# Kernel tuning notes

Measured on AMD Instinct MI355X. Metric: run time of the kernel, lower is better.

Reference implementation:

```python
"""Hybrid decoder layer: macaron SwiGLU pair around a Griffin-style gated parallel merge of two token mixers.

Input  x: (BATCH, SEQ, D_MODEL) float32.
Output y: (BATCH, SEQ, D_MODEL).
Per layer:
  x = x + 0.5 * SwiGLU_1(RMSNorm(x))
  u = RMSNorm(x); one combined input projection u @ w_in, whose columns are partitioned into
      NSA queries | NSA K/V (compressed, selected, window) | NSA branch gates | FoX q,k,v | FoX forget logits | 2 merge gates
  A = NSA(u)   (compressed-block + gathered top-k selected blocks + sliding window, gated; T5 relative bias; QK-norm)
  B = FoX(u)   (softmax attention with cumulative log-forget-gate bias, 128-query blocks; QK-norm)
  x = x + w_out( sigmoid(g_A) * (A @ w_o_nsa) + sigmoid(g_B) * (B @ w_o_fox) )
  x = x + 0.5 * SwiGLU_2(RMSNorm(x))
"""
import math
import jax, jax.numpy as jnp
from jax import lax
import numpy as np

D_MODEL = 1024
BATCH = 16
SEQ = 2048
DEPTH = 1

HEAD_DIM = 64
NSA_HEADS = 8
NSA_KV_GROUPS = 2
NSA_Q_PER_GROUP = NSA_HEADS // NSA_KV_GROUPS
CMP_BLOCK = 32
CMP_STRIDE = 16
CMP_HIDDEN = 128
SLC_BLOCK = 64
SLC_TOPK = 8
WINDOW = 512
FOX_HEADS = 8
Q_BLOCK = 128
D_FF = 2816
N_BUCKETS = 32
MAX_DISTANCE = 128
RMS_EPS = 1e-6
NEG_INF = -1.0e30
FORCE_BONUS = 1.0e4

NSA_W = NSA_HEADS * HEAD_DIM
NSA_KV_W = NSA_KV_GROUPS * HEAD_DIM
FOX_W = FOX_HEADS * HEAD_DIM
IN_SPLITS = (NSA_W, NSA_KV_W, NSA_KV_W, NSA_KV_W, NSA_KV_W, NSA_KV_W, NSA_KV_W, 3 * NSA_HEADS,
             FOX_W, FOX_W, FOX_W, FOX_HEADS, 2 * D_MODEL)
D_IN = sum(IN_SPLITS)


def _rms(x, g):
    xf = x.astype(jnp.float32)
    y = xf * lax.rsqrt(jnp.mean(xf * xf, axis=-1, keepdims=True) + RMS_EPS)
    return (y * g.astype(jnp.float32)).astype(x.dtype)


def _swiglu(x, w_up, w_down):
    gate, up = jnp.split(x @ w_up, 2, axis=-1)
    return (jax.nn.silu(gate) * up) @ w_down


def _t5_bucket(dist):
    n = jnp.maximum(dist, 0)
    max_exact = N_BUCKETS // 2
    nf = jnp.maximum(n, 1).astype(jnp.float32)
    large = max_exact + (jnp.log(nf / max_exact) / math.log(MAX_DISTANCE / max_exact)
                         * (N_BUCKETS - max_exact)).astype(jnp.int32)
    large = jnp.minimum(large, N_BUCKETS - 1)
    return jnp.where(n < max_exact, n, large)


def _masked_softmax(logits, mask):
    p = jax.nn.softmax(jnp.where(mask, logits, NEG_INF), axis=-1)
    return p * mask


def _compress(kv, pos, w1, w2):
    B, S, G, dh = kv.shape
    nc = (S - CMP_BLOCK) // CMP_STRIDE + 1
    idx = np.arange(nc)[:, None] * CMP_STRIDE + np.arange(CMP_BLOCK)[None, :]
    blocks = kv[:, idx] + pos[None, None, :, None, :]
    blocks = blocks.transpose(0, 3, 1, 2, 4).reshape(B, G, nc, CMP_BLOCK * dh)
    return jax.nn.silu(blocks @ w1) @ w2


def _hybrid_layer(x, ffn1_norm, ffn1_w_up, ffn1_w_down, mix_norm, w_in, b_forget, nsa_q_gain, nsa_k_gain,
                  fox_q_gain, fox_k_gain, cmp_pos_k, cmp_pos_v, cmp_k_w1, cmp_k_w2, cmp_v_w1, cmp_v_w2,
                  w_o_nsa, w_o_fox, w_out, ffn2_norm, ffn2_w_up, ffn2_w_down, rel_bias_table):
    B, S, D = x.shape
    G, R, H, dh, HB = NSA_KV_GROUPS, NSA_Q_PER_GROUP, NSA_HEADS, HEAD_DIM, FOX_HEADS
    nq = S // Q_BLOCK
    scale = 1.0 / math.sqrt(dh)
    f32 = jnp.float32
    t_pos = jnp.arange(S)
    starts = jnp.arange(nq) * Q_BLOCK

    x = x + 0.5 * _swiglu(_rms(x, ffn1_norm), ffn1_w_up, ffn1_w_down)

    u = _rms(x, mix_norm)
    split_pts = np.cumsum(np.array(IN_SPLITS))[:-1].tolist()
    qa, kc, vc, ks, vs, kw, vw, ga, qb, kb, vb, fb, gm = jnp.split(u @ w_in, split_pts, axis=-1)

    qa = _rms(qa.reshape(B, S, H, dh), nsa_q_gain) * scale
    qa = qa.reshape(B, S, G, R, dh).transpose(0, 2, 3, 1, 4)
    kc = _rms(_compress(kc.reshape(B, S, G, dh), cmp_pos_k, cmp_k_w1, cmp_k_w2), nsa_k_gain[0])
    vc = _compress(vc.reshape(B, S, G, dh), cmp_pos_v, cmp_v_w1, cmp_v_w2)
    ks = _rms(ks.reshape(B, S, G, dh), nsa_k_gain[1]).transpose(0, 2, 1, 3)
    vs = vs.reshape(B, S, G, dh).transpose(0, 2, 1, 3)
    kw = _rms(kw.reshape(B, S, G, dh), nsa_k_gain[2]).transpose(0, 2, 1, 3)
    vw = vw.reshape(B, S, G, dh).transpose(0, 2, 1, 3)

    dist_bias = rel_bias_table[_t5_bucket(t_pos)].T.reshape(G, R, S).astype(f32)

    nc = kc.shape[2]
    cmp_end = jnp.arange(nc) * CMP_STRIDE + CMP_BLOCK - 1
    dist_c = t_pos[:, None] - cmp_end[None, :]
    logit_c = (jnp.einsum('bgrsd,bgcd->bgrsc', qa, kc).astype(f32)
               + dist_bias[:, :, jnp.clip(dist_c, 0, S - 1)])
    p_c = _masked_softmax(logit_c, dist_c >= 0)
    o_cmp = jnp.einsum('bgrsc,bgcd->bgrsd', p_c.astype(vc.dtype), vc)

    ns = S // SLC_BLOCK
    ci = np.arange(nc)[:, None] * CMP_STRIDE
    sj = np.arange(ns)[None, :] * SLC_BLOCK
    overlap = ((ci <= sj + SLC_BLOCK - 1) & (ci + CMP_BLOCK - 1 >= sj)).astype(np.float32)
    imp = jnp.einsum('bgrsc,cj->bgsj', p_c, jnp.asarray(overlap))
    cur = t_pos // SLC_BLOCK
    blk = jnp.arange(ns)
    forced = (blk[None, :] == 0) | (blk[None, :] == cur[:, None]) | (blk[None, :] == cur[:, None] - 1)
    imp = jnp.where(blk[None, :] <= cur[:, None], imp + FORCE_BONUS * forced, NEG_INF)
    n_sel = min(SLC_TOPK, ns)
    _, sel_idx = lax.top_k(imp, n_sel)

    ks_blk = ks.reshape(B, G, ns, SLC_BLOCK, dh)
    vs_blk = vs.reshape(B, G, ns, SLC_BLOCK, dh)
    kw_pad = jnp.pad(kw, ((0, 0), (0, 0), (WINDOW, 0), (0, 0)))
    vw_pad = jnp.pad(vw, ((0, 0), (0, 0), (WINDOW, 0), (0, 0)))
    q_chunks = qa.reshape(B, G, R, nq, Q_BLOCK, dh).transpose(3, 0, 1, 2, 4, 5)
    idx_chunks = sel_idx.reshape(B, G, nq, Q_BLOCK, n_sel).transpose(2, 0, 1, 3, 4)
    bi = jnp.arange(B)[:, None, None, None]
    gi = jnp.arange(G)[None, :, None, None]
    n_keys = n_sel * SLC_BLOCK

    def nsa_block(args):
        q, idx, start = args
        t = start + jnp.arange(Q_BLOCK)
        k_sel = ks_blk[bi, gi, idx]
        v_sel = vs_blk[bi, gi, idx]
        tok = idx[..., None] * SLC_BLOCK + jnp.arange(SLC_BLOCK)
        dist = t[None, None, :, None, None] - tok
        bias = jax.vmap(lambda tab, d: tab[:, d], in_axes=(0, 1), out_axes=0)(
            dist_bias, jnp.clip(dist, 0, S - 1))
        bias = bias.transpose(2, 0, 1, 3, 4, 5)
        logit = jnp.einsum('bgrtd,bgtnld->bgrtnl', q, k_sel).astype(f32) + bias
        logit = logit.reshape(B, G, R, Q_BLOCK, n_keys)
        mask = (dist >= 0).reshape(B, G, 1, Q_BLOCK, n_keys)
        p = _masked_softmax(logit, mask)
        o_s = jnp.einsum('bgrtk,bgtkd->bgrtd', p.astype(v_sel.dtype),
                         v_sel.reshape(B, G, Q_BLOCK, n_keys, dh))
        k_win = lax.dynamic_slice_in_dim(kw_pad, start, WINDOW + Q_BLOCK, axis=2)
        v_win = lax.dynamic_slice_in_dim(vw_pad, start, WINDOW + Q_BLOCK, axis=2)
        s_pos = start - WINDOW + jnp.arange(WINDOW + Q_BLOCK)
        dist_w = t[:, None] - s_pos[None, :]
        mask_w = (dist_w >= 0) & (dist_w < WINDOW) & (s_pos[None, :] >= 0)
        logit_w = (jnp.einsum('bgrtd,bgsd->bgrts', q, k_win).astype(f32)
                   + dist_bias[:, :, jnp.clip(dist_w, 0, S - 1)])
        p_w = _masked_softmax(logit_w, mask_w)
        o_w = jnp.einsum('bgrts,bgsd->bgrtd', p_w.astype(v_win.dtype), v_win)
        return o_s, o_w

    o_slc, o_win = lax.map(nsa_block, (q_chunks, idx_chunks, starts))
    o_slc = o_slc.transpose(1, 0, 4, 2, 3, 5).reshape(B, S, H, dh)
    o_win = o_win.transpose(1, 0, 4, 2, 3, 5).reshape(B, S, H, dh)
    o_cmp = o_cmp.transpose(0, 3, 1, 2, 4).reshape(B, S, H, dh)
    g_nsa = jax.nn.sigmoid(ga).reshape(B, S, 3, H)[..., None]
    o_nsa = (g_nsa[:, :, 0] * o_cmp + g_nsa[:, :, 1] * o_slc + g_nsa[:, :, 2] * o_win).reshape(B, S, NSA_W)

    qb = (_rms(qb.reshape(B, S, HB, dh), fox_q_gain) * scale).transpose(0, 2, 1, 3)
    kb = _rms(kb.reshape(B, S, HB, dh), fox_k_gain).transpose(0, 2, 1, 3)
    vb = vb.reshape(B, S, HB, dh).transpose(0, 2, 1, 3)
    log_f = jax.nn.log_sigmoid((fb + b_forget).astype(f32))
    cum = jnp.cumsum(log_f, axis=1).transpose(0, 2, 1)
    qb_chunks = qb.reshape(B, HB, nq, Q_BLOCK, dh).transpose(2, 0, 1, 3, 4)
    cum_chunks = cum.reshape(B, HB, nq, Q_BLOCK).transpose(2, 0, 1, 3)

    def fox_block(args):
        q, cq, start = args
        t = start + jnp.arange(Q_BLOCK)
        logit = (jnp.einsum('bhtd,bhsd->bhts', q, kb).astype(f32)
                 + cq[..., None] - cum[:, :, None, :])
        p = _masked_softmax(logit, t_pos[None, :] <= t[:, None])
        return jnp.einsum('bhts,bhsd->bhtd', p.astype(vb.dtype), vb)

    o_fox = lax.map(fox_block, (qb_chunks, cum_chunks, starts))
    o_fox = o_fox.transpose(1, 0, 3, 2, 4).reshape(B, S, FOX_W)

    gate_a, gate_b = jnp.split(jax.nn.sigmoid(gm), 2, axis=-1)
    merged = gate_a * (o_nsa @ w_o_nsa) + gate_b * (o_fox @ w_o_fox)
    x = x + merged @ w_out

    x = x + 0.5 * _swiglu(_rms(x, ffn2_norm), ffn2_w_up, ffn2_w_down)
    return x


def setup_inputs(seed: int = 0) -> dict:
    key = jax.random.key(seed)
    ks = jax.random.split(key, 24)
    f32 = jnp.float32
    L = DEPTH

    def nrm(k, shape, fan_in):
        return jax.random.normal(k, shape, f32) * (fan_in ** -0.5)

    def gain(k, shape):
        return 1.0 + 0.1 * jax.random.normal(k, shape, f32)

    return {
        'x': jax.random.normal(ks[0], (BATCH, SEQ, D_MODEL), f32),
        'ffn1_norm': gain(ks[1], (L, D_MODEL)),
        'ffn1_w_up': nrm(ks[2], (L, D_MODEL, 2 * D_FF), D_MODEL),
        'ffn1_w_down': nrm(ks[3], (L, D_FF, D_MODEL), D_FF),
        'mix_norm': gain(ks[4], (L, D_MODEL)),
        'w_in': nrm(ks[5], (L, D_MODEL, D_IN), D_MODEL),
        'b_forget': jax.random.uniform(ks[6], (L, FOX_HEADS), f32, 1.0, 5.0),
        'nsa_q_gain': gain(ks[7], (L, HEAD_DIM)),
        'nsa_k_gain': gain(ks[8], (L, 3, HEAD_DIM)),
        'fox_q_gain': gain(ks[9], (L, HEAD_DIM)),
        'fox_k_gain': gain(ks[10], (L, HEAD_DIM)),
        'cmp_pos_k': 0.1 * jax.random.normal(ks[11], (L, CMP_BLOCK, HEAD_DIM), f32),
        'cmp_pos_v': 0.1 * jax.random.normal(ks[12], (L, CMP_BLOCK, HEAD_DIM), f32),
        'cmp_k_w1': nrm(ks[13], (L, CMP_BLOCK * HEAD_DIM, CMP_HIDDEN), CMP_BLOCK * HEAD_DIM),
        'cmp_k_w2': nrm(ks[14], (L, CMP_HIDDEN, HEAD_DIM), CMP_HIDDEN),
        'cmp_v_w1': nrm(ks[15], (L, CMP_BLOCK * HEAD_DIM, CMP_HIDDEN), CMP_BLOCK * HEAD_DIM),
        'cmp_v_w2': nrm(ks[16], (L, CMP_HIDDEN, HEAD_DIM), CMP_HIDDEN),
        'w_o_nsa': nrm(ks[17], (L, NSA_W, D_MODEL), NSA_W),
        'w_o_fox': nrm(ks[18], (L, FOX_W, D_MODEL), FOX_W),
        'w_out': nrm(ks[19], (L, D_MODEL, D_MODEL), D_MODEL),
        'ffn2_norm': gain(ks[20], (L, D_MODEL)),
        'ffn2_w_up': nrm(ks[21], (L, D_MODEL, 2 * D_FF), D_MODEL),
        'ffn2_w_down': nrm(ks[22], (L, D_FF, D_MODEL), D_FF),
        'rel_bias_table': 0.5 * jax.random.normal(ks[23], (N_BUCKETS, NSA_HEADS), f32),
    }


def reference(x, ffn1_norm, ffn1_w_up, ffn1_w_down, mix_norm, w_in, b_forget, nsa_q_gain, nsa_k_gain,
              fox_q_gain, fox_k_gain, cmp_pos_k, cmp_pos_v, cmp_k_w1, cmp_k_w2, cmp_v_w1, cmp_v_w2,
              w_o_nsa, w_o_fox, w_out, ffn2_norm, ffn2_w_up, ffn2_w_down, rel_bias_table):
    for layer in range(DEPTH):
        x = _hybrid_layer(x, ffn1_norm[layer], ffn1_w_up[layer], ffn1_w_down[layer], mix_norm[layer],
                          w_in[layer], b_forget[layer], nsa_q_gain[layer], nsa_k_gain[layer],
                          fox_q_gain[layer], fox_k_gain[layer], cmp_pos_k[layer], cmp_pos_v[layer],
                          cmp_k_w1[layer], cmp_k_w2[layer], cmp_v_w1[layer], cmp_v_w2[layer],
                          w_o_nsa[layer], w_o_fox[layer], w_out[layer], ffn2_norm[layer],
                          ffn2_w_up[layer], ffn2_w_down[layer], rel_bias_table)
    return x
```

## Files before the change

kernel.hip:

```cpp
#include <hip/hip_runtime.h>
#include <hip/hip_cooperative_groups.h>
#include <cstdio>
#include <cstdint>
namespace cg = cooperative_groups;

namespace pg8 {
#define PG8_LAS __attribute__((address_space(3)))
typedef unsigned short bf16_t;
typedef short bf16x8 __attribute__((ext_vector_type(8)));
typedef float f32x4 __attribute__((ext_vector_type(4)));
typedef unsigned u32x4 __attribute__((ext_vector_type(4)));
constexpr int BM = 256, BK = 64, HALF = 128, HTB = HALF * BK * 2  , STAGE_BYTES = 8 * HTB, NXCD = 8, WGM = 8;

__host__ __device__ __forceinline__ int lds_byte(int r, int c) { const int st = (r >> 4) * 2 + (c >> 5), rr = r & 15, cc = c & 31, ob = rr * 64 + cc * 2; return st * 1024 + (ob ^ (((ob >> 9) & 1) << 5)); }
__host__ __device__ __forceinline__ void stage_rc(int b, int& R, int& C) { const int st = b / 1024, sb = b % 1024, swz = sb ^ (((sb >> 9) & 1) << 5); R = (st >> 1) * 16 + swz / 64; C = (st & 1) * 32 + (swz % 64) / 2; }
__host__ __device__ __forceinline__ int perm32(int rho) { const int n = rho >> 4, i = rho & 15; return 8 * (i >> 2) + 4 * n + (i & 3); }

struct Unit { int pm, pn; };
struct Gemm { const bf16_t* A; const bf16_t* Bt; int M, N, K; };

struct StaticOrder {
    int nM, nN, nwg, G, c;
    __host__ __device__ void init(int M, int N, int G_, int c_) { nM = M / BM; nN = N / BM; nwg = nM * nN; G = G_; c = c_; }
    __host__ __device__ bool next(int i, Unit& u) const {
        const long L = (long)i * G + c; if (L >= nwg) return false;
        int wgid = (int)L; { const int q = nwg / NXCD, r = nwg % NXCD, xcd = wgid % NXCD, off = wgid / NXCD; wgid = (xcd < r ? xcd * (q + 1) : r * (q + 1) + (xcd - r) * q) + off; }
        const int nig = WGM * nN, gid = wgid / nig, fm = gid * WGM, gsz = (nM - fm) < WGM ? (nM - fm) : WGM;
        u.pm = fm + ((wgid % nig) % gsz); u.pn = (wgid % nig) / gsz; return true;
    }
    __device__ __forceinline__ void a_ready(const Unit&) const {}
    __device__ __forceinline__ void done(const Unit&) const {}
};

typedef float f32x2 __attribute__((ext_vector_type(2)));
typedef __bf16 bf16x2_t __attribute__((ext_vector_type(2)));
typedef unsigned u32x2 __attribute__((ext_vector_type(2)));
__device__ __forceinline__ unsigned cvt_pk_bf16(float lo, float hi) { f32x2 v = {lo, hi}; bf16x2_t b = __builtin_convertvector(v, bf16x2_t); return __builtin_bit_cast(unsigned, b); }
__device__ __forceinline__ float bf_lo(unsigned w) { return __uint_as_float(w << 16); }
__device__ __forceinline__ float bf_hi(unsigned w) { return __uint_as_float(w & 0xffff0000u); }
constexpr float LOG2E = 1.4426950408889634f;
__device__ __forceinline__ float fast_sigmoid(float x) { return __builtin_amdgcn_rcpf(1.0f + __builtin_amdgcn_exp2f(-x * LOG2E)); }
__device__ __forceinline__ float silu_f(float x) { return x * fast_sigmoid(x); }
constexpr float RMS_EPS = 1e-6f;
__device__ __forceinline__ float row_rinv(const float* ssq, int row, int fq) {
    const f32x4 p = *(const f32x4*)(ssq + (size_t)row * 16 + 4 * fq);
    float s = (p[0] + p[1]) + (p[2] + p[3]);
    s += __shfl_xor(s, 16); s += __shfl_xor(s, 32);
    return __builtin_amdgcn_rsqf(s * (1.0f / 1024.0f) + RMS_EPS);
}

__device__ __forceinline__ void row_rinv8(float (&rs)[8], const float* ssq, int row0, int fq) {
    f32x4 pr[8];
#pragma unroll
    for (int q = 0; q < 8; ++q) pr[q] = *(const f32x4*)(ssq + (size_t)(row0 + (q >> 2) * HALF + (q & 3) * 16) * 16 + 4 * fq);
#pragma unroll
    for (int q = 0; q < 8; ++q) { float s = (pr[q][0] + pr[q][1]) + (pr[q][2] + pr[q][3]); s += __shfl_xor(s, 16); s += __shfl_xor(s, 32); rs[q] = __builtin_amdgcn_rsqf(s * (1.0f / 1024.0f) + RMS_EPS); }
}
struct EpiSwiGLU {
    static constexpr bool PERM = true, AFTER_DRAIN = false;
    bf16_t* H; int ldh; const float* ssq;
    __device__ __forceinline__ void operator()(const f32x4 (&acc)[2][2][4][2], const Unit& u, int wr, int wc, int fr, int fq) const {
        const int row0 = u.pm * BM + wr * 64 + fr, col0 = u.pn * HALF + wc * 32 + 8 * fq;
        float rsv[8]; row_rinv8(rsv, ssq, row0, fq);
#pragma unroll
        for (int ai = 0; ai < 2; ++ai)
#pragma unroll
            for (int m = 0; m < 4; ++m) { const int row = row0 + ai * HALF + m * 16; const float rs = rsv[ai * 4 + m];
                float o[8];
#pragma unroll
                for (int n = 0; n < 2; ++n)
#pragma unroll
                    for (int i = 0; i < 4; ++i) { const float g = acc[ai][0][m][n][i] * rs, up = acc[ai][1][m][n][i] * rs; o[4 * n + i] = silu_f(g) * up; }
                u32x4 w; w.x = cvt_pk_bf16(o[0], o[1]); w.y = cvt_pk_bf16(o[2], o[3]); w.z = cvt_pk_bf16(o[4], o[5]); w.w = cvt_pk_bf16(o[6], o[7]);
                *(u32x4*)(H + (size_t)row * ldh + col0) = w; }
    }
};

struct EpiResid {
    static constexpr bool PERM = false, AFTER_DRAIN = false;
    const float* base; float* out; float alpha; bf16_t* xb; float* ssq;
    __device__ __forceinline__ void operator()(const f32x4 (&acc)[2][2][4][2], const Unit& u, int wr, int wc, int fr, int fq) const {
        const int row0 = u.pm * BM + wr * 64 + fr, col0 = u.pn * BM + wc * 32 + 4 * fq;
#pragma unroll
        for (int ai = 0; ai < 2; ++ai) {
            f32x4 bs[4][2][2];
#pragma unroll
            for (int m = 0; m < 4; ++m) { const size_t off = (size_t)(row0 + ai * HALF + m * 16) * 1024 + col0;
#pragma unroll
                for (int bj = 0; bj < 2; ++bj)
#pragma unroll
                    for (int n = 0; n < 2; ++n) bs[m][bj][n] = *(const f32x4*)(base + off + bj * HALF + n * 16); }
            asm volatile("" ::: "memory");
#pragma unroll
            for (int m = 0; m < 4; ++m) { const int row = row0 + ai * HALF + m * 16; const size_t off = (size_t)row * 1024 + col0; float ss = 0.f;
#pragma unroll
                for (int bj = 0; bj < 2; ++bj)
#pragma unroll
                    for (int n = 0; n < 2; ++n) { const f32x4 v = bs[m][bj][n] + acc[ai][bj][m][n] * alpha;
                        *(f32x4*)(out + off + bj * HALF + n * 16) = v; ss += (v[0] * v[0] + v[1] * v[1]) + (v[2] * v[2] + v[3] * v[3]);
                        if (xb) { u32x2 w; w.x = cvt_pk_bf16(v[0], v[1]); w.y = cvt_pk_bf16(v[2], v[3]); *(u32x2*)(xb + off + bj * HALF + n * 16) = w; } }
                if (ssq) { ss += __shfl_xor(ss, 16); ss += __shfl_xor(ss, 32); if (fq == 0) ssq[(size_t)row * 16 + 4 * u.pn + wc] = ss; } }
            asm volatile("" ::: "memory");
        }
    }
};

struct EpiGate {
    static constexpr bool PERM = true, AFTER_DRAIN = false;
    bf16_t* T; const bf16_t* gate; int goff; bool first;
    __device__ __forceinline__ void operator()(const f32x4 (&acc)[2][2][4][2], const Unit& u, int wr, int wc, int fr, int fq) const {
        const int row0 = u.pm * BM + wr * 64 + fr, col0 = u.pn * BM + wc * 32 + 8 * fq;
#pragma unroll
        for (int ai = 0; ai < 2; ++ai) {
            u32x4 gw[4][2], tw[4][2];
#pragma unroll
            for (int m = 0; m < 4; ++m)
#pragma unroll
                for (int bj = 0; bj < 2; ++bj) { const int row = row0 + ai * HALF + m * 16, c = col0 + bj * HALF;
                    gw[m][bj] = *(const u32x4*)(gate + (size_t)row * 2048 + goff + c);
                    tw[m][bj] = first ? (u32x4){0u, 0u, 0u, 0u} : *(const u32x4*)(T + (size_t)row * 1024 + c); }
            asm volatile("" ::: "memory");
#pragma unroll
            for (int m = 0; m < 4; ++m)
#pragma unroll
                for (int bj = 0; bj < 2; ++bj) { const int row = row0 + ai * HALF + m * 16, c = col0 + bj * HALF;
                    float o[8];
#pragma unroll
                    for (int q = 0; q < 4; ++q) { o[2 * q] = bf_lo(gw[m][bj][q]) * acc[ai][bj][m][q >> 1][(2 * q) & 3] + bf_lo(tw[m][bj][q]); o[2 * q + 1] = bf_hi(gw[m][bj][q]) * acc[ai][bj][m][q >> 1][(2 * q + 1) & 3] + bf_hi(tw[m][bj][q]); }
                    u32x4 w; w.x = cvt_pk_bf16(o[0], o[1]); w.y = cvt_pk_bf16(o[2], o[3]); w.z = cvt_pk_bf16(o[4], o[5]); w.w = cvt_pk_bf16(o[6], o[7]);
                    *(u32x4*)(T + (size_t)row * 1024 + c) = w; }
            asm volatile("" ::: "memory");
        }
    }
};

struct ProjOut { bf16_t *QA, *KC, *VC, *KS, *VS, *KW, *VW, *QB, *KB, *VB, *GM; float *GA, *LF; };
constexpr float QSCALE = 0.125f * LOG2E;
struct EpiProj {
    static constexpr bool PERM = true, AFTER_DRAIN = false;
    ProjOut P; const float* ssq; const float *nsa_q_gain, *nsa_k_gain, *fox_q_gain, *fox_k_gain, *b_forget;
    __device__ __forceinline__ void operator()(const f32x4 (&acc)[2][2][4][2], const Unit& u, int wr, int wc, int fr, int fq) const {
        const int row0 = u.pm * BM + wr * 64 + fr; const int pn = u.pn;
        if (pn == 19) {
            if (wc != 0) return;
            f32x4 bfv[2]; bfv[0] = *(const f32x4*)(b_forget); bfv[1] = *(const f32x4*)(b_forget + 4);
            float rsv[8]; row_rinv8(rsv, ssq, row0, fq);
#pragma unroll
            for (int ai = 0; ai < 2; ++ai)
#pragma unroll
                for (int m = 0; m < 4; ++m) { const int row = row0 + ai * HALF + m * 16; const float rs = rsv[ai * 4 + m];
#pragma unroll
                    for (int n = 0; n < 2; ++n) { const f32x4 v = acc[ai][0][m][n] * rs; f32x4 o;
                        if (fq < 3) {
#pragma unroll
                            for (int i = 0; i < 4; ++i) o[i] = 1.0f / (1.0f + __expf(-v[i]));
                            *(f32x4*)(P.GA + (size_t)row * 24 + 8 * fq + 4 * n) = o;
                        } else {
#pragma unroll
                            for (int i = 0; i < 4; ++i) { const float x = v[i] + bfv[n][i]; o[i] = fminf(x, 0.f) - log1pf(__expf(-fabsf(x))); }
                            *(f32x4*)(P.LF + (size_t)row * 8 + 4 * n) = o;
                        } } }
            return;
        }
        int kind = 0; const float* gain = nullptr; float mul = 1.f; bf16_t* dst = nullptr; int pitch = 128;
        if (pn < 2) { kind = 1; gain = nsa_q_gain; mul = QSCALE; dst = P.QA + 256 * pn + 64 * wc; pitch = 512; }
        else if (pn == 2) { dst = (wc < 2) ? P.KC + 64 * wc : P.VC + 64 * (wc - 2); }
        else if (pn == 3) { if (wc < 2) { kind = 1; gain = nsa_k_gain + 64; dst = P.KS + 64 * wc; } else dst = P.VS + 64 * (wc - 2); }
        else if (pn == 4) { if (wc < 2) { kind = 1; gain = nsa_k_gain + 128; dst = P.KW + 64 * wc; } else dst = P.VW + 64 * (wc - 2); }
        else if (pn < 7) { kind = 1; gain = fox_q_gain; mul = QSCALE; dst = P.QB + 256 * (pn - 5) + 64 * wc; pitch = 512; }
        else if (pn < 9) { kind = 1; gain = fox_k_gain; dst = P.KB + 256 * (pn - 7) + 64 * wc; pitch = 512; }
        else if (pn < 11) { dst = P.VB + 256 * (pn - 9) + 64 * wc; pitch = 512; }
        else { kind = 2; dst = P.GM + 256 * (pn - 11) + 64 * wc; pitch = 2048; }
        f32x4 gv[2][2];
#pragma unroll
        for (int bj = 0; bj < 2; ++bj)
#pragma unroll
            for (int n = 0; n < 2; ++n) { gv[bj][n] = (f32x4){1.f, 1.f, 1.f, 1.f}; if (kind == 1) gv[bj][n] = *(const f32x4*)(gain + 32 * bj + 8 * fq + 4 * n); }
        float rsv[8]; row_rinv8(rsv, ssq, row0, fq);
#pragma unroll
        for (int ai = 0; ai < 2; ++ai)
#pragma unroll
            for (int m = 0; m < 4; ++m) { const int row = row0 + ai * HALF + m * 16; const float rs = rsv[ai * 4 + m];
                float hs = rs;
                if (kind == 1) { float ss = 0.f;
#pragma unroll
                    for (int bj = 0; bj < 2; ++bj)
#pragma unroll
                        for (int n = 0; n < 2; ++n) { const f32x4 v = acc[ai][bj][m][n] * rs; ss += (v[0] * v[0] + v[1] * v[1]) + (v[2] * v[2] + v[3] * v[3]); }
                    ss += __shfl_xor(ss, 16); ss += __shfl_xor(ss, 32); hs = rs * __builtin_amdgcn_rsqf(ss * (1.0f / 64.0f) + RMS_EPS) * mul; }
#pragma unroll
                for (int bj = 0; bj < 2; ++bj) { float o[8];
#pragma unroll
                    for (int n = 0; n < 2; ++n) { const f32x4 gvn = gv[bj][n];
#pragma unroll
                        for (int i = 0; i < 4; ++i) { float x = acc[ai][bj][m][n][i] * hs; if (kind == 2) x = fast_sigmoid(x); else x = x * gvn[i]; o[4 * n + i] = x; } }
                    u32x4 w; w.x = cvt_pk_bf16(o[0], o[1]); w.y = cvt_pk_bf16(o[2], o[3]); w.z = cvt_pk_bf16(o[4], o[5]); w.w = cvt_pk_bf16(o[6], o[7]);
                    *(u32x4*)(dst + (size_t)row * pitch + 32 * bj + 8 * fq) = w; } }
    }
};

template <class Epi, class Sched, bool ALIGN_EPI = false, bool SP2 = false>
__device__ __forceinline__ void gemm_phase(PG8_LAS unsigned char* lds, const Gemm g, const Sched& S, const Epi& E, int tid_in) {
    int tid_ = tid_in; asm volatile("" : "+v"(tid_));
    const int tid = tid_, wid = __builtin_amdgcn_readfirstlane(tid >> 6), lane = tid & 63, wr = wid >> 2, wc = wid & 3, fr = lane & 15, fq = lane >> 4;
    const int K = g.K, nt = K / BK;
    unsigned voffA[2], voffB[2];
#pragma unroll
    for (int i = 0; i < 2; ++i) { int R, C; stage_rc(tid * 16 + i * 8192, R, C); const int Rb = Epi::PERM ? ((R & ~31) + perm32(R & 31)) : R;
        voffA[i] = (unsigned)(R * K + C) * 2u; voffB[i] = (unsigned)(Rb * K + C) * 2u; }
    const size_t kstep = (size_t)(BK * 2);
    const size_t hstep = (size_t)HALF * K * 2;
    const size_t tstep = 2 * hstep;
    const unsigned ldsw = (unsigned)wid * 1024u;
    const int aoff = lds_byte(wr * 64 + fr, fq * 8), boff = lds_byte(wc * 32 + fr, fq * 8);
#define PG8_SA(b, h) (((b) * 2 + (h)) * HTB)
#define PG8_SB(b, h) ((4 + (b) * 2 + (h)) * HTB)
#define PG8_STAGE(bufoff, gbase, voff) do { _Pragma("unroll") for (int _i = 0; _i < 2; ++_i) \
        __builtin_amdgcn_global_load_lds((const unsigned*)((const char*)(gbase) + (voff)[_i]), (PG8_LAS unsigned*)(lds + (bufoff) + ldsw + _i * 8192), 16, 0, 0); } while (0)
#define PG8_LDA(dst, b, h) do { _Pragma("unroll") for (int m = 0; m < 4; ++m) _Pragma("unroll") for (int k = 0; k < 2; ++k) dst[m][k] = *(const PG8_LAS bf16x8*)(lds + PG8_SA(b, h) + aoff + m * 2048 + k * 1024); } while (0)
#define PG8_LDB(dst, b, h) do { _Pragma("unroll") for (int n = 0; n < 2; ++n) _Pragma("unroll") for (int k = 0; k < 2; ++k) dst[n][k] = *(const PG8_LAS bf16x8*)(lds + PG8_SB(b, h) + boff + n * 2048 + k * 1024); } while (0)
#define PG8_MMA(ai, bj, At, Bt) do { __builtin_amdgcn_s_setprio(1); _Pragma("unroll") for (int m = 0; m < 4; ++m) _Pragma("unroll") for (int n = 0; n < 2; ++n) _Pragma("unroll") for (int k = 0; k < 2; ++k) \
        acc[ai][bj][m][n] = __builtin_amdgcn_mfma_f32_16x16x32_bf16(Bt[n][k], At[m][k], acc[ai][bj][m][n], 0, 0, 0); __builtin_amdgcn_s_setprio(0); } while (0)
#define PG8_WAIT_V(n) asm volatile("s_waitcnt vmcnt(" #n ")" ::: "memory")
#define PG8_WAIT_L(n) asm volatile("s_waitcnt lgkmcnt(" #n ")" ::: "memory")
#define PG8_BAR __builtin_amdgcn_s_barrier()
#define PG8_SCHED __builtin_amdgcn_sched_barrier(0)
    Unit cur, nxt; int ui = 0;
    if (!S.next(0, cur)) return;
    f32x4 acc[2][2][4][2];
#pragma unroll
    for (int a = 0; a < 2; ++a)
#pragma unroll
        for (int b = 0; b < 2; ++b)
#pragma unroll
            for (int m = 0; m < 4; ++m)
#pragma unroll
                for (int n = 0; n < 2; ++n) acc[a][b][m][n] = (f32x4){0.f, 0.f, 0.f, 0.f};
    bf16x8 At[4][2], B0[2][2], B1[2][2];
    const char* cA = (const char*)g.A + (size_t)cur.pm * tstep; const char* cB = (const char*)g.Bt + (size_t)cur.pn * tstep;
    S.a_ready(cur);
    if constexpr (SP2) {
        PG8_STAGE(PG8_SB(0, 0), cB, voffB); PG8_STAGE(PG8_SB(0, 1), cB + hstep, voffB); PG8_STAGE(PG8_SA(0, 0), cA, voffA); PG8_STAGE(PG8_SA(0, 1), cA + hstep, voffA);
        if (wr == 1) PG8_BAR;
        PG8_WAIT_V(2); PG8_BAR;
        PG8_STAGE(PG8_SB(1, 0), cB + kstep, voffB); PG8_STAGE(PG8_SA(1, 0), cA + kstep, voffA); PG8_STAGE(PG8_SB(1, 1), cB + hstep + kstep, voffB);
        PG8_WAIT_V(6); PG8_BAR;
    } else {
        PG8_STAGE(PG8_SB(0, 0), cB, voffB); PG8_STAGE(PG8_SA(0, 0), cA, voffA); PG8_STAGE(PG8_SB(0, 1), cB + hstep, voffB); PG8_STAGE(PG8_SA(0, 1), cA + hstep, voffA);
        if (wr == 1) PG8_BAR;
        PG8_WAIT_V(4); PG8_BAR;
        PG8_STAGE(PG8_SB(1, 0), cB + kstep, voffB); PG8_STAGE(PG8_SA(1, 0), cA + kstep, voffA); PG8_STAGE(PG8_SB(1, 1), cB + hstep + kstep, voffB);
        PG8_WAIT_V(6); PG8_BAR;
    }
    for (;;) {
        const bool has_next = S.next(ui + 1, nxt);
        const char* nA = has_next ? (const char*)g.A + (size_t)nxt.pm * tstep : cA; const char* nB = has_next ? (const char*)g.Bt + (size_t)nxt.pn * tstep : cB;
        for (int t = 0; t < nt; t += 2) {
            const bool last = (t == nt - 2);
            const char* a1 = cA + (size_t)(t + 1) * kstep;
            const char* a2 = last ? nA : cA + (size_t)(t + 2) * kstep; const char* b2 = last ? nB : cB + (size_t)(t + 2) * kstep;
            const char* a3 = a2 + kstep; const char* b3 = b2 + kstep;
            if (last && has_next) S.a_ready(nxt);
            if constexpr (SP2) {
            PG8_LDB(B0, 0, 0); PG8_LDB(B1, 0, 1); PG8_SCHED; PG8_LDA(At, 0, 0); PG8_STAGE(PG8_SA(1, 1), a1 + hstep, voffA);
            PG8_WAIT_V(8); PG8_WAIT_L(0); PG8_BAR; PG8_MMA(0, 0, At, B0); PG8_MMA(0, 1, At, B1); PG8_BAR; PG8_SCHED;
            PG8_LDA(At, 0, 1); PG8_STAGE(PG8_SB(0, 0), b2, voffB); PG8_STAGE(PG8_SB(0, 1), b2 + hstep, voffB); PG8_STAGE(PG8_SA(0, 0), a2, voffA);
            PG8_WAIT_V(8); PG8_WAIT_L(0); PG8_BAR; PG8_MMA(1, 0, At, B0); PG8_MMA(1, 1, At, B1); PG8_BAR; PG8_SCHED;
            PG8_LDB(B0, 1, 0); PG8_LDB(B1, 1, 1); PG8_SCHED; PG8_LDA(At, 1, 0); PG8_STAGE(PG8_SA(0, 1), a2 + hstep, voffA);
            PG8_WAIT_V(8); PG8_WAIT_L(0); PG8_BAR; PG8_MMA(0, 0, At, B0); PG8_MMA(0, 1, At, B1); PG8_BAR; PG8_SCHED;
            PG8_LDA(At, 1, 1); PG8_STAGE(PG8_SB(1, 0), b3, voffB); PG8_STAGE(PG8_SB(1, 1), b3 + hstep, voffB); PG8_STAGE(PG8_SA(1, 0), a3, voffA);
            PG8_WAIT_V(8); PG8_WAIT_L(0); PG8_BAR; PG8_MMA(1, 0, At, B0); PG8_MMA(1, 1, At, B1); PG8_BAR; PG8_SCHED;
            } else {
            PG8_LDB(B0, 0, 0); PG8_SCHED; PG8_LDA(At, 0, 0); PG8_STAGE(PG8_SA(1, 1), a1 + hstep, voffA);
            PG8_WAIT_L(8); PG8_BAR; PG8_WAIT_L(0); PG8_MMA(0, 0, At, B0); PG8_BAR; PG8_SCHED;
            PG8_LDB(B1, 0, 1); PG8_STAGE(PG8_SB(0, 0), b2, voffB);
            PG8_BAR; PG8_WAIT_L(0); PG8_MMA(0, 1, At, B1); PG8_BAR;
            PG8_LDA(At, 0, 1); PG8_STAGE(PG8_SA(0, 0), a2, voffA);
            PG8_BAR; PG8_WAIT_L(0); PG8_MMA(1, 0, At, B0); PG8_BAR; PG8_SCHED;
            PG8_STAGE(PG8_SB(0, 1), b2 + hstep, voffB);
            PG8_WAIT_V(6); PG8_BAR; PG8_MMA(1, 1, At, B1); PG8_BAR;
            PG8_LDB(B0, 1, 0); PG8_SCHED; PG8_LDA(At, 1, 0); PG8_STAGE(PG8_SA(0, 1), a2 + hstep, voffA);
            PG8_WAIT_L(8); PG8_BAR; PG8_WAIT_L(0); PG8_MMA(0, 0, At, B0); PG8_BAR; PG8_SCHED;
            PG8_LDB(B1, 1, 1); PG8_STAGE(PG8_SB(1, 0), b3, voffB);
            PG8_BAR; PG8_WAIT_L(0); PG8_MMA(0, 1, At, B1); PG8_BAR;
            PG8_LDA(At, 1, 1); PG8_STAGE(PG8_SA(1, 0), a3, voffA);
            PG8_BAR; PG8_WAIT_L(0); PG8_MMA(1, 0, At, B0); PG8_BAR; PG8_SCHED;
            PG8_STAGE(PG8_SB(1, 1), b3 + hstep, voffB);
            PG8_WAIT_V(6); PG8_BAR; PG8_MMA(1, 1, At, B1); PG8_BAR;
            }
        }
        if constexpr (ALIGN_EPI) { if (wr == 0) PG8_BAR; }
        if constexpr (!Epi::AFTER_DRAIN) { E(acc, cur, wr, wc, fr, fq); S.done(cur); }
        if (!has_next) break;
#pragma unroll
        for (int a = 0; a < 2; ++a)
#pragma unroll
            for (int b = 0; b < 2; ++b)
#pragma unroll
                for (int m = 0; m < 4; ++m)
#pragma unroll
                    for (int n = 0; n < 2; ++n) acc[a][b][m][n] = (f32x4){0.f, 0.f, 0.f, 0.f};
        cur = nxt; cA = nA; cB = nB; ++ui;
        if constexpr (ALIGN_EPI) { if (wr == 1) PG8_BAR; }
    }
    PG8_WAIT_V(0);
    if constexpr (!ALIGN_EPI) { if (wr == 0) PG8_BAR; }
    PG8_BAR;
    if constexpr (Epi::AFTER_DRAIN) { E.fused(acc, cur, wr, wc, fr, fq, lds, wid, lane); S.done(cur); }
#undef PG8_SA
#undef PG8_SB
#undef PG8_STAGE
#undef PG8_LDA
#undef PG8_LDB
#undef PG8_MMA
#undef PG8_WAIT_V
#undef PG8_WAIT_L
#undef PG8_BAR
#undef PG8_SCHED
}
}

constexpr int BATCH = 16, SEQ = 2048, DM = 1024, MTOK = BATCH * SEQ, DFF = 2816, NUP = 2 * DFF, D_IN = 4896, NIN = 5120;
constexpr int NWAVES = 8, NTHREADS = 512;
#define LAS __attribute__((address_space(3)))
typedef pg8::bf16_t bf16_t;
typedef short bf16x8 __attribute__((ext_vector_type(8)));
typedef float f32x4 __attribute__((ext_vector_type(4)));
typedef float f32x16 __attribute__((ext_vector_type(16)));
typedef unsigned u32x4 __attribute__((ext_vector_type(4)));
typedef unsigned u32x2 __attribute__((ext_vector_type(2)));
typedef short s16x4 __attribute__((ext_vector_type(4)));
using pg8::cvt_pk_bf16; using pg8::LOG2E; using pg8::RMS_EPS;

constexpr size_t MiB = 1u << 20, KiB = 1u << 10;
constexpr size_t WS_WUP1 = 1 * MiB, WS_WDN1 = 12 * MiB, WS_WIN = 18 * MiB, WS_WON = 28 * MiB, WS_WOF = 29 * MiB, WS_WOUT = 30 * MiB, WS_WUP2 = 32 * MiB, WS_WDN2 = 43 * MiB;
constexpr size_t WS_CW1K = 49 * MiB, WS_CW1V = 49 * MiB + 512 * KiB, WS_CW2K = 50 * MiB, WS_CW2V = 50 * MiB + 64 * KiB, WS_TAB = 50 * MiB + 128 * KiB, WS_C1 = 50 * MiB + 192 * KiB;
constexpr size_t WS_KCMP = 51 * MiB, WS_VCMP = 51 * MiB + 512 * KiB, WS_SSQ = 52 * MiB, WS_GA = 54 * MiB, WS_LF = 57 * MiB;
constexpr size_t WS_XB = 58 * MiB;
constexpr size_t WS_A = 122 * MiB;
constexpr size_t A_QA = 0, A_KC = 32 * MiB, A_VC = 40 * MiB, A_KS = 48 * MiB, A_VS = 56 * MiB, A_KW = 64 * MiB, A_VW = 72 * MiB, A_QB = 80 * MiB, A_KB = 112 * MiB, A_VB = 144 * MiB, A_GM = 176 * MiB;
constexpr size_t WS_END = 426 * MiB;
constexpr int LDS_BYTES = 147456;

__constant__ unsigned char T5_BUCKET[128] = {0, 1, 2, 3, 4, 5, 6, 7, 8, 9, 10, 11, 12, 13, 14, 15, 16, 16, 16, 17, 17, 18, 18, 18, 19, 19, 19, 20, 20, 20, 20, 21, 21, 21, 21, 22, 22, 22, 22, 22, 23, 23, 23, 23, 23, 23, 24, 24, 24, 24, 24, 24, 25, 25, 25, 25, 25, 25, 25, 26, 26, 26, 26, 26, 26, 26, 26, 27, 27, 27, 27, 27, 27, 27, 27, 27, 27, 28, 28, 28, 28, 28, 28, 28, 28, 28, 28, 29, 29, 29, 29, 29, 29, 29, 29, 29, 29, 29, 29, 30, 30, 30, 30, 30, 30, 30, 30, 30, 30, 30, 30, 30, 30, 31, 31, 31, 31, 31, 31, 31, 31, 31, 31, 31, 31, 31, 31, 31};

struct Args { const float* in[24]; float* out; unsigned char* ws; int ph_lo, ph_hi; };

#define LDS_WAIT() asm volatile("s_waitcnt lgkmcnt(0)" ::: "memory")
__device__ __forceinline__ float wave_sum(float v) {
#pragma unroll
    for (int o = 1; o < 64; o <<= 1) v += __shfl_xor(v, o);
    return v;
}

template <int MODE> __device__ __forceinline__ int src_col(int n) {
    if (MODE == 0) return n;
    if (MODE == 1) { const int pn = n >> 8, bj = (n >> 7) & 1, q = n & 127; return bj * DFF + 128 * pn + q; }
    const int pn = n >> 8, bj = (n >> 7) & 1, wc = (n >> 5) & 3, j = n & 31, L = 256 * pn + 64 * wc + 32 * bj + j;
    if (L < 1280) return L;
    if (L < 2816) return 1304 + (L - 1280);
    if (L < 4864) return 2848 + (L - 2816);
    if (L < 4888) return 1280 + (L - 4864);
    if (L < 4896) return 2840 + (L - 4888);
    return -1;
}
template <int MODE> __device__ __forceinline__ void transpose_item(const float* W, int ldw, int K, int N, const float* ks, bf16_t* WT, LAS float* scr, int item, int lane) {
    const int nblk = N / 32, kb = item / nblk, nb = item % nblk, k0 = 64 * kb, n0 = 32 * nb;
    const int sc = src_col<MODE>(n0 + (lane & 31));
#pragma unroll 8
    for (int i = 0; i < 32; ++i) { const int kk = 2 * i + (lane >> 5); float v = 0.f; if (sc >= 0) v = W[(size_t)(k0 + kk) * ldw + sc]; if (ks) v *= ks[k0 + kk]; scr[kk * 33 + (lane & 31)] = v; }
    LDS_WAIT(); asm volatile("" ::: "memory");
    const int c = lane & 7;
#pragma unroll
    for (int j = 0; j < 4; ++j) { const int n = (lane >> 3) + 8 * j; const LAS float* s = scr + (8 * c) * 33 + n;
        u32x4 o; o.x = cvt_pk_bf16(s[0 * 33], s[1 * 33]); o.y = cvt_pk_bf16(s[2 * 33], s[3 * 33]); o.z = cvt_pk_bf16(s[4 * 33], s[5 * 33]); o.w = cvt_pk_bf16(s[6 * 33], s[7 * 33]);
        *(u32x4*)(WT + (size_t)(n0 + n) * K + k0 + 8 * c) = o; }
    LDS_WAIT(); asm volatile("" ::: "memory");
}

__device__ __forceinline__ void prep_phase(const Args& a, LAS unsigned char* lds, int vcu, int G, int wave, int lane) {
    unsigned char* ws = a.ws;
    LAS float* scr = (LAS float*)(lds + wave * 16384);
    const int gw = vcu * NWAVES + wave, NGW = G * NWAVES;
    constexpr int I_UP = (DM / 64) * (NUP / 32), I_DN = (DFF / 64) * (DM / 32), I_IN = (DM / 64) * (NIN / 32), I_O = (512 / 64) * (DM / 32), I_OUT = (DM / 64) * (DM / 32), I_C1 = (2048 / 64) * (128 / 32), I_C2 = (128 / 64) * (64 / 32);
    constexpr int NITEMS = 2 * I_UP + 2 * I_DN + I_IN + 2 * I_O + I_OUT + 2 * I_C1 + 2 * I_C2;
    for (int it = gw; it < NITEMS; it += NGW) {
        int r = it;
        if (r < I_UP) { transpose_item<1>(a.in[2], NUP, DM, NUP, a.in[1], (bf16_t*)(ws + WS_WUP1), scr, r, lane); continue; } r -= I_UP;
        if (r < I_UP) { transpose_item<1>(a.in[21], NUP, DM, NUP, a.in[20], (bf16_t*)(ws + WS_WUP2), scr, r, lane); continue; } r -= I_UP;
        if (r < I_DN) { transpose_item<0>(a.in[3], DM, DFF, DM, nullptr, (bf16_t*)(ws + WS_WDN1), scr, r, lane); continue; } r -= I_DN;
        if (r < I_DN) { transpose_item<0>(a.in[22], DM, DFF, DM, nullptr, (bf16_t*)(ws + WS_WDN2), scr, r, lane); continue; } r -= I_DN;
        if (r < I_IN) { transpose_item<2>(a.in[5], D_IN, DM, NIN, a.in[4], (bf16_t*)(ws + WS_WIN), scr, r, lane); continue; } r -= I_IN;
        if (r < I_O) { transpose_item<0>(a.in[17], DM, 512, DM, nullptr, (bf16_t*)(ws + WS_WON), scr, r, lane); continue; } r -= I_O;
        if (r < I_O) { transpose_item<0>(a.in[18], DM, 512, DM, nullptr, (bf16_t*)(ws + WS_WOF), scr, r, lane); continue; } r -= I_O;
        if (r < I_OUT) { transpose_item<0>(a.in[19], DM, DM, DM, nullptr, (bf16_t*)(ws + WS_WOUT), scr, r, lane); continue; } r -= I_OUT;
        if (r < I_C1) { transpose_item<0>(a.in[13], 128, 2048, 128, nullptr, (bf16_t*)(ws + WS_CW1K), scr, r, lane); continue; } r -= I_C1;
        if (r < I_C1) { transpose_item<0>(a.in[15], 128, 2048, 128, nullptr, (bf16_t*)(ws + WS_CW1V), scr, r, lane); continue; } r -= I_C1;
        if (r < I_C2) { transpose_item<0>(a.in[14], 64, 128, 64, nullptr, (bf16_t*)(ws + WS_CW2K), scr, r, lane); continue; } r -= I_C2;
        transpose_item<0>(a.in[16], 64, 128, 64, nullptr, (bf16_t*)(ws + WS_CW2V), scr, r, lane);
    }
    const float* x = a.in[0]; bf16_t* XB = (bf16_t*)(ws + WS_XB); float* SSQ = (float*)(ws + WS_SSQ);
    for (int m = gw; m < MTOK; m += NGW) {
        const f32x4* xr = (const f32x4*)(x + (size_t)m * DM) + lane; f32x4 v[4]; float s = 0.f;
#pragma unroll
        for (int j = 0; j < 4; ++j) { v[j] = xr[64 * j]; s += (v[j][0] * v[j][0] + v[j][1] * v[j][1]) + (v[j][2] * v[j][2] + v[j][3] * v[j][3]); }
        s = wave_sum(s);
        u32x2* o8 = (u32x2*)(XB + (size_t)m * DM) + lane;
#pragma unroll
        for (int j = 0; j < 4; ++j) { u32x2 w; w.x = cvt_pk_bf16(v[j][0], v[j][1]); w.y = cvt_pk_bf16(v[j][2], v[j][3]); o8[64 * j] = w; }
        if (lane < 16) SSQ[(size_t)m * 16 + lane] = (lane == 0) ? s : 0.f;
    }
    { float* TAB = (float*)(ws + WS_TAB); const float* tbl = a.in[23];
      for (int i = gw * 64 + lane; i < 8 * 128; i += NGW * 64) { const int h = i >> 7, d = i & 127; TAB[i] = tbl[(int)T5_BUCKET[d] * 8 + h] * LOG2E; } }
    { float* C1 = (float*)(ws + WS_C1);
      for (int o = gw; o < 256; o += NGW) { const int kv = o >> 7, n = o & 127; const float* pos = a.in[11 + kv]; const float* w1 = a.in[13 + 2 * kv]; float s = 0.f;
          for (int k = lane; k < 2048; k += 64) s += pos[k] * w1[(size_t)k * 128 + n];
          s = wave_sum(s); if (lane == 0) C1[o] = s; } }
}

constexpr int KVP = 144, KVT = 64 * KVP;
constexpr float NEG = -1.0e30f;
__device__ __forceinline__ int crow(int r, int h) { return (r & 3) + 8 * (r >> 2) + 4 * h; }
#define MFMA32(a, b, c) __builtin_amdgcn_mfma_f32_32x32x16_bf16((a), (b), (c), 0, 0, 0)
typedef short v4i16_t __attribute__((ext_vector_type(4)));
__device__ __forceinline__ s16x4 vtr(LAS const unsigned char* p) { return __builtin_bit_cast(s16x4, __builtin_amdgcn_ds_read_tr16_b64_v4i16((LAS v4i16_t*)p)); }

__device__ __forceinline__ void qk_tile(f32x16& p0, f32x16& p1, LAS const unsigned char* Kt, const bf16x8 (&qf)[4], int lane) {
    LAS const unsigned char* kp = Kt + (lane & 31) * KVP + 16 * (lane >> 5);
    f32x16 z = {}; p0 = z; p1 = z;
#pragma unroll
    for (int s = 0; s < 4; ++s) { const bf16x8 a0 = *(LAS const bf16x8*)(kp + 32 * s), a1 = *(LAS const bf16x8*)(kp + 32 * KVP + 32 * s);
        p0 = MFMA32(a0, qf[s], p0); p1 = MFMA32(a1, qf[s], p1); }
}
__device__ __forceinline__ void pv_tile(f32x16& o0, f32x16& o1, LAS const unsigned char* Vt, const bf16x8 (&pf)[4], int lane) {
    LAS const unsigned char* vp = Vt + (4 * (lane >> 5) + ((lane & 15) >> 2)) * KVP + (16 * ((lane >> 4) & 1) + 4 * (lane & 3)) * 2;
#pragma unroll
    for (int s = 0; s < 4; ++s) {
        const s16x4 l0 = vtr(vp + (16 * s) * KVP), h0 = vtr(vp + (16 * s + 8) * KVP), l1 = vtr(vp + (16 * s) * KVP + 64), h1 = vtr(vp + (16 * s + 8) * KVP + 64);
        const bf16x8 v0 = {l0[0], l0[1], l0[2], l0[3], h0[0], h0[1], h0[2], h0[3]}, v1 = {l1[0], l1[1], l1[2], l1[3], h1[0], h1[1], h1[2], h1[3]};
        o0 = MFMA32(v0, pf[s], o0); o1 = MFMA32(v1, pf[s], o1); }
}
__device__ __forceinline__ void pack_p(bf16x8 (&pf)[4], const f32x16& p0, const f32x16& p1) {
#pragma unroll
    for (int s = 0; s < 4; ++s) { const f32x16& p = (s < 2) ? p0 : p1; const int b = 8 * (s & 1);
        u32x4 w; w.x = cvt_pk_bf16(p[b], p[b + 1]); w.y = cvt_pk_bf16(p[b + 2], p[b + 3]); w.z = cvt_pk_bf16(p[b + 4], p[b + 5]); w.w = cvt_pk_bf16(p[b + 6], p[b + 7]);
        pf[s] = __builtin_bit_cast(bf16x8, w); }
}
struct FState { f32x16 o0, o1; float m, l; };
__device__ __forceinline__ void fstate_init(FState& st) { f32x16 z = {}; st.o0 = z; st.o1 = z; st.m = NEG; st.l = 0.f; }
__device__ __forceinline__ void softmax_pv(FState& st, f32x16& p0, f32x16& p1, LAS const unsigned char* Vt, int lane) {
    float mx = fmaxf(p0[0], p1[0]);
#pragma unroll
    for (int r = 1; r < 16; ++r) mx = fmaxf(mx, fmaxf(p0[r], p1[r]));
    mx = fmaxf(mx, __shfl_xor(mx, 32));
    const float mn = fmaxf(st.m, mx), alpha = __builtin_amdgcn_exp2f(st.m - mn);
    float sum = 0.f;
#pragma unroll
    for (int r = 0; r < 16; ++r) { const float e0 = (p0[r] > -1.0e29f) ? __builtin_amdgcn_exp2f(p0[r] - mn) : 0.f, e1 = (p1[r] > -1.0e29f) ? __builtin_amdgcn_exp2f(p1[r] - mn) : 0.f;
        p0[r] = e0; p1[r] = e1; sum += e0 + e1; }
    st.l = st.l * alpha + sum; st.m = mn; st.o0 *= alpha; st.o1 *= alpha;
    bf16x8 pf[4]; pack_p(pf, p0, p1);
    pv_tile(st.o0, st.o1, Vt, pf, lane);
}
__device__ __forceinline__ u32x4 tile_ld(const bf16_t* base, int pitch, int tid) { return *(const u32x4*)(base + (size_t)(tid >> 3) * pitch + (tid & 7) * 8); }
__device__ __forceinline__ void tile_st(LAS unsigned char* T, u32x4 v, int tid) { *(LAS u32x4*)(T + (tid >> 3) * KVP + (tid & 7) * 16) = v; }

template <int MODE> __device__ __forceinline__ void flash_loop(FState& st, unsigned tiles, const bf16_t* Kg, const bf16_t* Vg, int pitch, LAS unsigned char* kvb, const bf16x8 (&qf)[4],
                                                               LAS const float* aux, int t, int R0, unsigned selbits, int tq, int tid, int lane) {
    if (tiles == 0u) return;
    const int h = lane >> 5;
    int cur = 0;
    { const int j0 = __builtin_ctz(tiles); const u32x4 k = tile_ld(Kg + (size_t)(64 * j0) * pitch, pitch, tid), v = tile_ld(Vg + (size_t)(64 * j0) * pitch, pitch, tid);
      tile_st(kvb, k, tid); tile_st(kvb + KVT, v, tid); }
    __syncthreads();
    float cq = 0.f; if (MODE == 0) cq = aux[t];
    while (tiles) {
        const int j = __builtin_ctz(tiles); tiles &= tiles - 1u;
        u32x4 kn = {}, vn = {};
        if (tiles) { const int jn = __builtin_ctz(tiles); kn = tile_ld(Kg + (size_t)(64 * jn) * pitch, pitch, tid); vn = tile_ld(Vg + (size_t)(64 * jn) * pitch, pitch, tid); }
        LAS unsigned char* Kt = kvb + cur * 2 * KVT; LAS unsigned char* Vt = Kt + KVT;
        bool act;
        if (MODE == 0) act = (64 * j <= R0 + 31);
        else if (MODE == 1) act = __any((selbits >> j) & 1u);
        else act = true;
        if (act) {
            f32x16 p0, p1; qk_tile(p0, p1, Kt, qf, lane);
            const int kb = 64 * j + 4 * h;
            if (MODE == 0) {
#pragma unroll
                for (int g4 = 0; g4 < 4; ++g4) { const f32x4 c0 = *(LAS const f32x4*)(aux + kb + 8 * g4), c1 = *(LAS const f32x4*)(aux + kb + 8 * g4 + 32);
#pragma unroll
                    for (int i = 0; i < 4; ++i) { p0[4 * g4 + i] += cq - c0[i]; p1[4 * g4 + i] += cq - c1[i]; } }
                if (64 * j + 63 > R0) {
#pragma unroll
                    for (int r = 0; r < 16; ++r) { const int kp = kb + (r & 3) + 8 * (r >> 2); if (kp > t) p0[r] = NEG; if (kp + 32 > t) p1[r] = NEG; } }
            } else {
                if (j + 3 <= tq) { const float c31 = aux[127];
#pragma unroll
                    for (int r = 0; r < 16; ++r) { p0[r] += c31; p1[r] += c31; }
                } else {
#pragma unroll
                    for (int r = 0; r < 16; ++r) { const int d0 = t - (kb + (r & 3) + 8 * (r >> 2)), d1 = d0 - 32;
                        p0[r] += aux[min(max(d0, 0), 127)]; p1[r] += aux[min(max(d1, 0), 127)]; }
                }
                if (MODE == 1) {
                    const bool sel = (selbits >> j) & 1u;
                    if (j == tq) {
#pragma unroll
                        for (int r = 0; r < 16; ++r) { const int kp = kb + (r & 3) + 8 * (r >> 2); if (!sel || kp > t) p0[r] = NEG; if (!sel || kp + 32 > t) p1[r] = NEG; }
                    } else {
#pragma unroll
                        for (int r = 0; r < 16; ++r) { if (!sel) { p0[r] = NEG; p1[r] = NEG; } }
                    }
                } else {
                    if (j == tq || j + 8 == tq) {
#pragma unroll
                        for (int r = 0; r < 16; ++r) { const int d0 = t - (kb + (r & 3) + 8 * (r >> 2)), d1 = d0 - 32; if (d0 < 0 || d0 >= 512) p0[r] = NEG; if (d1 < 0 || d1 >= 512) p1[r] = NEG; }
                    }
                }
            }
            softmax_pv(st, p0, p1, Vt, lane);
        }
        if (tiles) { LAS unsigned char* Kn = kvb + (cur ^ 1) * 2 * KVT; tile_st(Kn, kn, tid); tile_st(Kn + KVT, vn, tid); }
        __syncthreads();
        cur ^= 1;
    }
}
__device__ __forceinline__ void store_ot(bf16_t* orow, const f32x16& o0, const f32x16& o1, int h) {
#pragma unroll
    for (int g4 = 0; g4 < 4; ++g4) { u32x2 w0, w1; w0.x = cvt_pk_bf16(o0[4 * g4], o0[4 * g4 + 1]); w0.y = cvt_pk_bf16(o0[4 * g4 + 2], o0[4 * g4 + 3]); w1.x = cvt_pk_bf16(o1[4 * g4], o1[4 * g4 + 1]); w1.y = cvt_pk_bf16(o1[4 * g4 + 2], o1[4 * g4 + 3]);
        *(u32x2*)(orow + 8 * g4 + 4 * h) = w0; *(u32x2*)(orow + 32 + 8 * g4 + 4 * h) = w1; }
}

__device__ __forceinline__ void compress_unit(int U, const Args& a, LAS unsigned char* lds, int tid, int wave, int lane) {
    unsigned char* ws = a.ws;
    const int kv = U & 1, ct = (U >> 1) & 3, g = (U >> 3) & 1, b = U >> 4;
    const bf16_t* SRC = (const bf16_t*)(ws + WS_A + (kv ? A_VC : A_KC));
    const bf16_t* W1T = (const bf16_t*)(ws + (kv ? WS_CW1V : WS_CW1K));
    const bf16_t* W2T = (const bf16_t*)(ws + (kv ? WS_CW2V : WS_CW2K));
    const float* C1 = (const float*)(ws + WS_C1) + 128 * kv;
    bf16_t* DST = (bf16_t*)(ws + (kv ? WS_VCMP : WS_KCMP)) + (size_t)((b * 2 + g) * 128 + 32 * ct) * 64;
    LAS float* hid = (LAS float*)lds;
    LAS unsigned char* hb = lds + 16640;
    LAS float* out2 = (LAS float*)(lds + 16640 + 8704);
    const int nt = wave & 3, kh = wave >> 2, i = lane & 31, h = lane >> 5;
    const int c = min(32 * ct + i, 126);
    const bf16_t* arow = SRC + (size_t)(b * SEQ + 16 * c + 16 * kh) * 128 + 64 * g + 8 * h;
    const bf16_t* brow = W1T + (size_t)(32 * nt + i) * 2048 + (16 * kh) * 64 + 8 * h;
    f32x16 acc = {};
#pragma unroll 4
    for (int lt = 0; lt < 16; ++lt)
#pragma unroll
        for (int s = 0; s < 4; ++s) { const bf16x8 av = *(const bf16x8*)(arow + lt * 128 + 16 * s), bv = *(const bf16x8*)(brow + lt * 64 + 16 * s); acc = MFMA32(av, bv, acc); }
    if (kh == 1) {
#pragma unroll
        for (int r = 0; r < 16; ++r) hid[crow(r, h) * 129 + 32 * nt + i] = acc[r];
    }
    __syncthreads();
    if (kh == 0) { const float c1 = C1[32 * nt + i];
#pragma unroll
        for (int r = 0; r < 16; ++r) { const float v = acc[r] + hid[crow(r, h) * 129 + 32 * nt + i] + c1; const float sv = pg8::silu_f(v);
            *(LAS bf16_t*)(hb + crow(r, h) * 272 + (32 * nt + i) * 2) = (bf16_t)(cvt_pk_bf16(sv, 0.f) & 0xffffu); }
    }
    __syncthreads();
    if (wave < 2) { f32x16 a2 = {};
#pragma unroll
        for (int s = 0; s < 8; ++s) { const bf16x8 av = *(LAS const bf16x8*)(hb + i * 272 + (16 * s + 8 * h) * 2), bv = *(const bf16x8*)(W2T + (size_t)(32 * wave + i) * 128 + 16 * s + 8 * h); a2 = MFMA32(av, bv, a2); }
#pragma unroll
        for (int r = 0; r < 16; ++r) out2[crow(r, h) * 65 + 32 * wave + i] = a2[r];
    }
    __syncthreads();
    { const int cl = tid >> 4, e4 = (tid & 15) * 4; float v[4]; float ss = 0.f;
#pragma unroll
      for (int q = 0; q < 4; ++q) { v[q] = out2[cl * 65 + e4 + q]; ss += v[q] * v[q]; }
      if (kv == 0) { ss += __shfl_xor(ss, 1); ss += __shfl_xor(ss, 2); ss += __shfl_xor(ss, 4); ss += __shfl_xor(ss, 8);
          const float rs = __builtin_amdgcn_rsqf(ss * (1.0f / 64.0f) + RMS_EPS); const float* gn = a.in[8];
#pragma unroll
          for (int q = 0; q < 4; ++q) v[q] = v[q] * rs * gn[e4 + q]; }
      if (32 * ct + cl >= 127) { v[0] = 0.f; v[1] = 0.f; v[2] = 0.f; v[3] = 0.f; }
      u32x2 w; w.x = cvt_pk_bf16(v[0], v[1]); w.y = cvt_pk_bf16(v[2], v[3]); *(u32x2*)(DST + (size_t)cl * 64 + e4) = w; }
    __syncthreads();
}

__device__ __forceinline__ void fox_unit(int b, int hh, int qb, const Args& a, LAS unsigned char* lds, int tid, int wave, int lane) {
    unsigned char* ws = a.ws;
    const bf16_t* QB = (const bf16_t*)(ws + WS_A + A_QB); const bf16_t* KB = (const bf16_t*)(ws + WS_A + A_KB); const bf16_t* VB = (const bf16_t*)(ws + WS_A + A_VB);
    const float* LF = (const float*)(ws + WS_LF); bf16_t* OF = (bf16_t*)(ws + WS_XB + 32 * MiB);
    LAS float* cum2 = (LAS float*)(lds + 4 * KVT); LAS float* wsum = (LAS float*)(lds + 4 * KVT + 8192);
    const int nrows = 256 * (qb + 1), h = lane >> 5;
    { float v[4];
#pragma unroll
      for (int i = 0; i < 4; ++i) { const int s = 4 * tid + i; v[i] = (s < nrows) ? LF[(size_t)(b * SEQ + s) * 8 + hh] : 0.f; }
      v[1] += v[0]; v[2] += v[1]; v[3] += v[2];
      float tot = v[3];
#pragma unroll
      for (int off = 1; off < 64; off <<= 1) { const float tt = __shfl_up(tot, off); if (lane >= off) tot += tt; }
      if (lane == 63) wsum[wave] = tot;
      __syncthreads();
      float base = 0.f;
      for (int i = 0; i < wave; ++i) base += wsum[i];
      const float excl = (tot - v[3]) + base;
#pragma unroll
      for (int i = 0; i < 4; ++i) cum2[4 * tid + i] = (v[i] + excl) * LOG2E;
      __syncthreads(); }
    const int R0 = 256 * qb + 32 * wave, t = R0 + (lane & 31); const size_t row = (size_t)b * SEQ + t;
    bf16x8 qf[4];
#pragma unroll
    for (int s = 0; s < 4; ++s) qf[s] = *(const bf16x8*)(QB + row * 512 + hh * 64 + 16 * s + 8 * h);
    FState st; fstate_init(st);
    const unsigned tiles = (qb == 7) ? 0xffffffffu : ((1u << (4 * qb + 4)) - 1u);
    flash_loop<0>(st, tiles, KB + (size_t)b * SEQ * 512 + hh * 64, VB + (size_t)b * SEQ * 512 + hh * 64, 512, lds, qf, cum2, t, R0, 0u, 0, tid, lane);
    float l = st.l + __shfl_xor(st.l, 32); const float inv = (l > 0.f) ? 1.0f / l : 0.f;
    st.o0 *= inv; st.o1 *= inv;
    store_ot(OF + row * 512 + hh * 64, st.o0, st.o1, h);
    __syncthreads();
}

constexpr int NL_CMP = 4 * KVT, NL_IMP = 8 * KVT, NL_SEL = NL_IMP + 4 * 64 * 33 * 4, NL_UNI = NL_SEL + 256, NL_TAB = NL_SEL + 512;
__device__ __forceinline__ void nsa_unit(int b, int g, int tq, const Args& a, LAS unsigned char* lds, int tid, int wave, int lane) {
    unsigned char* ws = a.ws;
    const bf16_t* QA = (const bf16_t*)(ws + WS_A + A_QA);
    const bf16_t* KS = (const bf16_t*)(ws + WS_A + A_KS); const bf16_t* VS = (const bf16_t*)(ws + WS_A + A_VS);
    const bf16_t* KW = (const bf16_t*)(ws + WS_A + A_KW); const bf16_t* VW = (const bf16_t*)(ws + WS_A + A_VW);
    const bf16_t* KCM = (const bf16_t*)(ws + WS_KCMP) + (size_t)(b * 2 + g) * 128 * 64; const bf16_t* VCM = (const bf16_t*)(ws + WS_VCMP) + (size_t)(b * 2 + g) * 128 * 64;
    const float* GA = (const float*)(ws + WS_GA); bf16_t* ON = (bf16_t*)(ws + WS_XB);
    LAS unsigned char* cmpb = lds + NL_CMP;
    LAS float* imp = (LAS float*)(lds + NL_IMP);
    LAS unsigned* selm = (LAS unsigned*)(lds + NL_SEL); LAS unsigned* uni = (LAS unsigned*)(lds + NL_UNI);
    const int hr = wave >> 1, th = wave & 1, head = 4 * g + hr, h = lane >> 5, tl = 32 * th + (lane & 31), t = 64 * tq + tl;
    const size_t row = (size_t)b * SEQ + t;
    LAS const float* tabh = (LAS const float*)(lds + NL_TAB) + 128 * head;
    bf16x8 qf[4];
#pragma unroll
    for (int s = 0; s < 4; ++s) qf[s] = *(const bf16x8*)(QA + row * 512 + head * 64 + 16 * s + 8 * h);
    const int nct = (4 * tq + 3 > 64) ? 2 : 1;
    for (int i = 0; i < nct; ++i) { tile_st(cmpb + i * KVT, tile_ld(KCM + (size_t)i * 64 * 64, 64, tid), tid); tile_st(cmpb + (2 + i) * KVT, tile_ld(VCM + (size_t)i * 64 * 64, 64, tid), tid); }
    if (tid == 0) uni[0] = 0u;
    __syncthreads();
    f32x16 acc0, acc1;
    {
#define CMP_LOGITS(ti) do { qk_tile(p0, p1, cmpb + (ti) * KVT, qf, lane); \
            _Pragma("unroll") for (int r = 0; r < 16; ++r) { const int c = 64 * (ti) + crow(r, h); const int d0 = t - (16 * c + 31), d1 = d0 - 512; \
                p0[r] = (d0 >= 0) ? p0[r] + tabh[min(d0, 127)] : NEG; p1[r] = (d1 >= 0) ? p1[r] + tabh[min(d1, 127)] : NEG; } } while (0)
        f32x16 p0, p1; float mx = NEG, sum = 0.f;
#define CMP_PASS1(ti) do { CMP_LOGITS(ti); float tm = fmaxf(p0[0], p1[0]); _Pragma("unroll") for (int r = 1; r < 16; ++r) tm = fmaxf(tm, fmaxf(p0[r], p1[r])); \
            tm = fmaxf(tm, __shfl_xor(tm, 32)); const float mn = fmaxf(mx, tm); float sacc = 0.f; \
            _Pragma("unroll") for (int r = 0; r < 16; ++r) { sacc += ((p0[r] > -1.0e29f) ? __builtin_amdgcn_exp2f(p0[r] - mn) : 0.f) + ((p1[r] > -1.0e29f) ? __builtin_amdgcn_exp2f(p1[r] - mn) : 0.f); } \
            sum = sum * __builtin_amdgcn_exp2f(mx - mn) + sacc; mx = mn; } while (0)
        CMP_PASS1(0);
        if (nct > 1) CMP_PASS1(1);
        sum += __shfl_xor(sum, 32);
        const float inv = (sum > 0.f) ? 1.0f / sum : 0.f;
        f32x16 z = {}; acc0 = z; acc1 = z;
        LAS float* ip = imp + (hr * 64 + tl) * 33 + h; float carry = 0.f;
#define IMP_TILE(P, T) _Pragma("unroll") for (int qd = 0; qd < 4; ++qd) { const float own = (P[4 * qd] + P[4 * qd + 1]) + (P[4 * qd + 2] + P[4 * qd + 3]); const float rc = __shfl_xor(P[4 * qd + 3], 32); \
              ip[2 * (4 * (T) + qd)] = own + (h ? rc : carry); carry = rc; }
#define CMP_PASS2(ti) do { CMP_LOGITS(ti); \
            _Pragma("unroll") for (int r = 0; r < 16; ++r) { p0[r] = (p0[r] > -1.0e29f) ? __builtin_amdgcn_exp2f(p0[r] - mx) * inv : 0.f; p1[r] = (p1[r] > -1.0e29f) ? __builtin_amdgcn_exp2f(p1[r] - mx) * inv : 0.f; } \
            IMP_TILE(p0, 2 * (ti)) IMP_TILE(p1, 2 * (ti) + 1) \
            bf16x8 pf[4]; pack_p(pf, p0, p1); pv_tile(acc0, acc1, cmpb + (2 + (ti)) * KVT, pf, lane); } while (0)
        CMP_PASS2(0);
        if (nct > 1) CMP_PASS2(1);
#undef CMP_LOGITS
#undef CMP_PASS1
#undef CMP_PASS2
#undef IMP_TILE
        const float g_c = GA[row * 24 + head];
        acc0 *= g_c; acc1 *= g_c;
    }
    __syncthreads();
    if (tid < 64) {
        LAS float* r0 = imp + tid * 33;
        for (int j = 0; j <= tq; ++j) { float s = (r0[j] + imp[(64 + tid) * 33 + j]) + (imp[(128 + tid) * 33 + j] + imp[(192 + tid) * 33 + j]); r0[j] = s; }
        unsigned sel = 1u | (1u << tq); if (tq > 0) sel |= 1u << (tq - 1);
        const int need = 8 - __builtin_popcount(sel);
        for (int it = 0; it < need; ++it) { int best = -1; float bv = -3.0e38f;
            for (int j = 0; j <= tq; ++j) { if (!((sel >> j) & 1u)) { const float v = r0[j]; if (v > bv) { bv = v; best = j; } } }
            if (best >= 0) sel |= 1u << best; }
        selm[tid] = sel; atomicOr((unsigned*)uni, sel);
    }
    __syncthreads();
    const unsigned selbits = selm[tl], utiles = uni[0];
    { FState st; fstate_init(st);
      flash_loop<1>(st, utiles, KS + (size_t)b * SEQ * 128 + 64 * g, VS + (size_t)b * SEQ * 128 + 64 * g, 128, lds, qf, tabh, t, 0, selbits, tq, tid, lane);
      float l = st.l + __shfl_xor(st.l, 32); int l2 = lane; asm volatile("" : "+v"(l2)); const size_t row2 = (size_t)b * SEQ + 64 * tq + 32 * th + (l2 & 31);
      const float g_s = GA[row2 * 24 + 8 + head]; const float sc = (l > 0.f) ? g_s / l : 0.f;
      acc0 += st.o0 * sc; acc1 += st.o1 * sc; }
    { FState st; fstate_init(st);
      const int jlo = max(tq - 8, 0); const unsigned hi = (tq == 31) ? 0xffffffffu : ((1u << (tq + 1)) - 1u); const unsigned wt = hi & ~((1u << jlo) - 1u);
      flash_loop<2>(st, wt, KW + (size_t)b * SEQ * 128 + 64 * g, VW + (size_t)b * SEQ * 128 + 64 * g, 128, lds, qf, tabh, t, 0, 0u, tq, tid, lane);
      float l = st.l + __shfl_xor(st.l, 32); int l2 = lane; asm volatile("" : "+v"(l2)); const size_t row2 = (size_t)b * SEQ + 64 * tq + 32 * th + (l2 & 31);
      const float g_w = GA[row2 * 24 + 16 + head]; const float sc = (l > 0.f) ? g_w / l : 0.f;
      acc0 += st.o0 * sc; acc1 += st.o1 * sc;
      store_ot(ON + row2 * 512 + head * 64, acc0, acc1, l2 >> 5); }
    __syncthreads();
}
#define XB_TMO      128
#define XB_XCNT(j)  (256  + 64 * (j))
#define XB_XSUB(j)  (1280 + 64 * (j))
#define XB_XGEN(j)  (2304 + 64 * (j))
#define XB_TOP      3328
#define XB_TOPGEN   3392
#define XCD_BAR_WORDS 3456
#define XB_SPIN_CAP (1u << 18)

__device__ __forceinline__ unsigned xb_ld(unsigned* p)              { return __hip_atomic_load(p, __ATOMIC_RELAXED, __HIP_MEMORY_SCOPE_AGENT); }
__device__ __forceinline__ unsigned xb_add(unsigned* p, unsigned v) { return __hip_atomic_fetch_add(p, v, __ATOMIC_RELAXED, __HIP_MEMORY_SCOPE_AGENT); }
__device__ __forceinline__ unsigned xb_xcc_id() { return (unsigned)__builtin_amdgcn_s_getreg((3 << 11) | 20) & 0xFu; }
#define XB_SPIN(cond, bar) do { unsigned _sp = 0; while (cond) { __builtin_amdgcn_s_sleep(1); \
    if ((++_sp & 255u) == 0u) { if (xb_ld(&(bar)[XB_TMO])) break; if (_sp > XB_SPIN_CAP) { atomicAdd(&(bar)[XB_TMO], 1u); break; } } } } while (0)

struct XcdBarrier {
    unsigned* bar; unsigned x;
    volatile LAS unsigned* st;
};

__device__ __forceinline__ XcdBarrier xcd_barrier_post(unsigned* bar, volatile LAS unsigned* st, int tid) {
    XcdBarrier b; b.bar = bar; b.x = xb_xcc_id(); b.st = st;
    if (tid == 0) (void)xb_add(&bar[XB_XCNT(b.x)], 1u);
    return b;
}
__device__ __forceinline__ void xcd_barrier_complete(unsigned* bar, unsigned x, unsigned& nloc, unsigned& nx) {
    const unsigned G = gridDim.x;
    unsigned sum, cnt, mine, sp = 0u;
    for (;;) {
        sum = 0u; cnt = 0u; mine = 0u;
#pragma unroll
        for (unsigned j = 0; j < 16; ++j) { const unsigned c = xb_ld(&bar[XB_XCNT(j)]); sum += c; cnt += (c > 0u) ? 1u : 0u; mine = (j == x) ? c : mine; }
        if (sum == G) break;
        __builtin_amdgcn_s_sleep(1);
        if ((++sp & 255u) == 0u) { if (xb_ld(&bar[XB_TMO])) break; if (sp > XB_SPIN_CAP) { atomicAdd(&bar[XB_TMO], 1u); break; } }
    }
    nloc = mine > 0u ? mine : 1u; nx = cnt > 0u ? cnt : 1u;
}

__device__ __forceinline__ void xcd_barrier(const XcdBarrier& b, int tid) {
    asm volatile("s_waitcnt vmcnt(0)" ::: "memory");
    __syncthreads();
    if (tid == 0) {
        unsigned* bar = b.bar;
        __builtin_amdgcn_s_waitcnt(0);
        unsigned nloc = b.st[0], nx = b.st[1];
        if (nloc == 0u) { xcd_barrier_complete(bar, b.x, nloc, nx); b.st[0] = nloc; b.st[1] = nx; }
        const unsigned old = xb_add(&bar[XB_XSUB(b.x)], 1u);
        const unsigned gen = old / nloc;
        if (old + 1u == (gen + 1u) * nloc) {
            __builtin_amdgcn_fence(__ATOMIC_RELEASE, "agent");
            asm volatile("s_waitcnt vmcnt(0)" ::: "memory");
            const unsigned og = xb_add(&bar[XB_TOP], 1u);
            const unsigned tg = og / nx;
            if (og + 1u == (tg + 1u) * nx) xb_add(&bar[XB_TOPGEN], 1u);
            else XB_SPIN(xb_ld(&bar[XB_TOPGEN]) == tg, bar);
            __builtin_amdgcn_fence(__ATOMIC_ACQUIRE, "agent");
            xb_add(&bar[XB_XGEN(b.x)], 1u);
            asm volatile("s_waitcnt vmcnt(0)" ::: "memory");
        } else {
            XB_SPIN(xb_ld(&bar[XB_XGEN(b.x)]) == gen, bar);
            __builtin_amdgcn_fence(__ATOMIC_ACQUIRE, "agent");
            asm volatile("s_waitcnt vmcnt(0)" ::: "memory");
        }
    }
    __syncthreads();
}

constexpr int NPHASE = 11;
#ifndef PHMASK
#define PHMASK 0xfff
#endif
#ifndef MK_MULTI_LAUNCH
#define MK_MULTI_LAUNCH 0
#endif
__global__ void __launch_bounds__(NTHREADS, 2) fwd_kernel(Args a) {
    extern __shared__ __attribute__((aligned(16))) unsigned char lds_raw[];
    LAS unsigned char* lds = (LAS unsigned char*)lds_raw;
    const int G = gridDim.x, bx = blockIdx.x, vcu = (G % 8 == 0) ? (bx % 8) * (G / 8) + bx / 8 : bx;
    unsigned char* const ws = a.ws;
#define P_XB ((bf16_t*)(ws + WS_XB))
#define P_HB ((bf16_t*)(ws + WS_A))
#define P_MERGED ((bf16_t*)(ws + WS_A))
#define P_SSQ ((float*)(ws + WS_SSQ))
#define P_GM ((bf16_t*)(ws + WS_A + A_GM))
    const int lo = a.ph_lo, hi = a.ph_hi;
    const int wave_s = __builtin_amdgcn_readfirstlane(threadIdx.x >> 6);
#define MYTID() (wave_s * 64 + (int)__builtin_amdgcn_mbcnt_hi(~0u, __builtin_amdgcn_mbcnt_lo(~0u, 0u)))
#define IN(k) (lo <= (k) && (k) < hi)

#define GRID_BARRIER() do { XcdBarrier bar_; bar_.bar = (unsigned*)ws; bar_.x = xb_xcc_id(); bar_.st = (volatile LAS unsigned*)(lds + 131072); xcd_barrier(bar_, MYTID()); } while (0)
#define SYNC_AFTER(k) do { if (IN(k) && IN((k) + 1)) GRID_BARRIER(); } while (0)
#define OPAQUE_TID() int tid = MYTID(); asm volatile("" : "+v"(tid)); const int lane = tid & 63, wave = __builtin_amdgcn_readfirstlane(tid >> 6); (void)lane; (void)wave
#define GEMM_SWIGLU(k, WOFF) if (IN(k)) { pg8::Gemm g{P_XB, (const bf16_t*)(ws + (WOFF)), MTOK, NUP, DM}; pg8::StaticOrder S; S.init(MTOK, NUP, G, bx); pg8::EpiSwiGLU E{P_HB, DFF, P_SSQ}; \
        pg8::gemm_phase<pg8::EpiSwiGLU, pg8::StaticOrder, true, true>(lds, g, S, E, MYTID()); }
#define GEMM_RESID(k, APTR, WOFF, KDIM, BASE, ALPHA, XBP, SSQP) if (IN(k)) { pg8::Gemm g{(APTR), (const bf16_t*)(ws + (WOFF)), MTOK, DM, (KDIM)}; pg8::StaticOrder S; S.init(MTOK, DM, G, bx); \
        pg8::EpiResid E{(BASE), a.out, (ALPHA), (XBP), (SSQP)}; pg8::gemm_phase<pg8::EpiResid, pg8::StaticOrder, true, true>(lds, g, S, E, MYTID()); }
#define GEMM_GATE(k, APTR, WOFF, GOFF, FIRST) if (IN(k)) { pg8::Gemm g{(APTR), (const bf16_t*)(ws + (WOFF)), MTOK, DM, 512}; pg8::StaticOrder S; S.init(MTOK, DM, G, bx); \
        pg8::EpiGate E{P_MERGED, P_GM, (GOFF), (FIRST)}; pg8::gemm_phase<pg8::EpiGate, pg8::StaticOrder, true, true>(lds, g, S, E, MYTID()); }
    { volatile LAS unsigned* stw = (volatile LAS unsigned*)(lds + 131072); if (threadIdx.x == 0) { stw[0] = 0u; stw[1] = 0u; } __syncthreads(); }
    (void)xcd_barrier_post((unsigned*)ws, (volatile LAS unsigned*)(lds + 131072), (int)threadIdx.x);
    if (IN(0)) { OPAQUE_TID(); prep_phase(a, lds, vcu, G, wave, lane); }
    if (IN(0) && IN(1)) cg::this_grid().sync();
    GEMM_SWIGLU(1, WS_WUP1)
    SYNC_AFTER(1);
    GEMM_RESID(2, P_HB, WS_WDN1, DFF, a.in[0], 0.5f, P_XB, P_SSQ)
    SYNC_AFTER(2);
    if (IN(3)) {
        pg8::Gemm g{P_XB, (const bf16_t*)(ws + WS_WIN), MTOK, NIN, DM}; pg8::StaticOrder S; S.init(MTOK, NIN, G, bx);
        pg8::EpiProj E; unsigned char* A = ws + WS_A;
        E.P.QA = (bf16_t*)(A + A_QA); E.P.KC = (bf16_t*)(A + A_KC); E.P.VC = (bf16_t*)(A + A_VC); E.P.KS = (bf16_t*)(A + A_KS); E.P.VS = (bf16_t*)(A + A_VS); E.P.KW = (bf16_t*)(A + A_KW); E.P.VW = (bf16_t*)(A + A_VW);
        E.P.QB = (bf16_t*)(A + A_QB); E.P.KB = (bf16_t*)(A + A_KB); E.P.VB = (bf16_t*)(A + A_VB); E.P.GM = P_GM; E.P.GA = (float*)(ws + WS_GA); E.P.LF = (float*)(ws + WS_LF);
        E.ssq = P_SSQ; E.nsa_q_gain = a.in[7]; E.nsa_k_gain = a.in[8]; E.fox_q_gain = a.in[9]; E.fox_k_gain = a.in[10]; E.b_forget = a.in[6];
        pg8::gemm_phase<pg8::EpiProj, pg8::StaticOrder, true, true>(lds, g, S, E, MYTID());
    }
    SYNC_AFTER(3);
    if (IN(4)) { OPAQUE_TID();
        for (int U = vcu; U < 256; U += G) { int tu = tid; asm volatile("" : "+v"(tu)); compress_unit(U, a, lds, tu, wave, tu & 63); }
        for (int U = vcu; U < 1024; U += G) { const int i = U >> 8, v = U & 255, bh = v >> 1, half = v & 1; const int qb = (i == 0) ? half : (i == 1) ? 7 - half : (i == 2) ? 2 + half : 5 - half;
            int tu = tid; asm volatile("" : "+v"(tu)); fox_unit(bh >> 3, bh & 7, qb, a, lds, tu, wave, tu & 63); }
    }
    SYNC_AFTER(4);
    if (IN(5)) { OPAQUE_TID();
        { const float* TAB = (const float*)(ws + WS_TAB); LAS float* tl = (LAS float*)(lds + NL_TAB); for (int i = tid; i < 1024; i += NTHREADS) tl[i] = TAB[i]; }
        __syncthreads();
        for (int U = vcu; U < 1024; U += G) { const int i = U >> 8, v = U & 255, bg = v >> 3, s = v & 7; const int tq = (i == 0) ? s : (i == 1) ? 15 - s : (i == 2) ? 16 + s : 31 - s;
            int tu = tid; asm volatile("" : "+v"(tu)); nsa_unit(bg >> 1, bg & 1, tq, a, lds, tu, wave, tu & 63); }
    }
    SYNC_AFTER(5);
    GEMM_GATE(6, P_XB, WS_WON, 0, true)
    GEMM_GATE(7, P_XB + (size_t)MTOK * 512, WS_WOF, 1024, false)
    SYNC_AFTER(7);
    GEMM_RESID(8, P_MERGED, WS_WOUT, DM, a.out, 1.0f, P_XB, P_SSQ)
    SYNC_AFTER(8);
    GEMM_SWIGLU(9, WS_WUP2)
    SYNC_AFTER(9);
    GEMM_RESID(10, P_HB, WS_WDN2, DFF, a.out, 0.5f, (bf16_t*)nullptr, (float*)nullptr)
}

extern "C" void kernel_launch(void* const* d_in, const int* in_sizes, int n_in, void* d_out, int out_size, void* d_ws, size_t ws_size, hipStream_t stream) {
    static int grid = 0;
    if (grid == 0) {
        if (n_in != 24 || in_sizes[0] != MTOK * DM || out_size != MTOK * DM || ws_size < WS_END) { fprintf(stderr, "kernel_launch: unexpected shapes (n_in %d, in0 %d, out %d, ws %zu < %zu)\n", n_in, n_in > 0 ? in_sizes[0] : -1, out_size, ws_size, (size_t)WS_END); grid = -1; return; }
        int dev = 0, cus = 0, per_cu = 0;
        if (hipGetDevice(&dev) != hipSuccess || hipDeviceGetAttribute(&cus, hipDeviceAttributeMultiprocessorCount, dev) != hipSuccess) { grid = -1; return; }
        if (hipFuncSetAttribute((const void*)fwd_kernel, hipFuncAttributeMaxDynamicSharedMemorySize, LDS_BYTES) != hipSuccess) { fprintf(stderr, "kernel_launch: hipFuncSetAttribute failed\n"); grid = -1; return; }
        if (hipOccupancyMaxActiveBlocksPerMultiprocessor(&per_cu, (const void*)fwd_kernel, NTHREADS, LDS_BYTES) != hipSuccess || per_cu < 1) { fprintf(stderr, "kernel_launch: occupancy query reports %d blocks per CU\n", per_cu); (void)hipGetLastError(); grid = -1; return; }
        grid = cus;
    }
    if (grid < 0) return;
    if (hipMemsetAsync(d_ws, 0, 65536, stream) != hipSuccess) { fprintf(stderr, "kernel_launch: memset of the control words failed\n"); return; }
    Args a{};
    for (int i = 0; i < 24; ++i) a.in[i] = (const float*)d_in[i];
    a.out = (float*)d_out; a.ws = (unsigned char*)d_ws;
#if MK_MULTI_LAUNCH
    for (int ph = 0; ph < NPHASE; ++ph) { a.ph_lo = ph; a.ph_hi = ph + 1; hipLaunchKernelGGL(fwd_kernel, dim3(grid), dim3(NTHREADS), LDS_BYTES, stream, a); }
#else
    a.ph_lo = 0; a.ph_hi = NPHASE;
    void* args[] = {&a};
    const hipError_t e = hipLaunchCooperativeKernel((const void*)fwd_kernel, dim3(grid), dim3(NTHREADS), args, LDS_BYTES, stream);
    if (e != hipSuccess) fprintf(stderr, "kernel_launch: cooperative launch failed: %s (grid %d)\n", hipGetErrorString(e), grid);
#endif
}
```

Measured before the change: 2.288 ms.

## Keep residual stream in bf16, swizzle V tiles, lazy softmax rescale, prefetch deeper

The residual epilogues now read and write the intermediate residual as bf16 in the workspace instead of fp32 in the output buffer, and write fp32 only at the final stage. Attention outputs are redirected into dead projection buffers so they no longer overwrite the XB copy. The flash loop gains a two-tile-deep prefetch, XOR-swizzled V tiles in LDS, a lazy softmax max-rescale that only triggers past a threshold, precomputed padded bias tables, and sign-folded forget cumulants. The prep phase also batches loads for the weight transpose and the row norms. Rounding the residual to bf16 between layers lowers precision, and the lazy rescale and buffer aliasing add correctness risk.

Result: faster. 2.062 ms (-9.9%).

```diff
diff --git a/kernel.hip b/kernel.hip
--- a/kernel.hip
+++ b/kernel.hip
@@ -77,28 +77,40 @@
 };
 
 struct EpiResid {
-    static constexpr bool PERM = false, AFTER_DRAIN = false;
-    const float* base; float* out; float alpha; bf16_t* xb; float* ssq;
+    static constexpr bool PERM = true, AFTER_DRAIN = false;
+    const float* bf; const bf16_t* bb; float* of; bf16_t* ob; float alpha; float* ssq;
     __device__ __forceinline__ void operator()(const f32x4 (&acc)[2][2][4][2], const Unit& u, int wr, int wc, int fr, int fq) const {
-        const int row0 = u.pm * BM + wr * 64 + fr, col0 = u.pn * BM + wc * 32 + 4 * fq;
+        const int row0 = u.pm * BM + wr * 64 + fr, col0 = u.pn * BM + wc * 32 + 8 * fq;
 #pragma unroll
         for (int ai = 0; ai < 2; ++ai) {
             f32x4 bs[4][2][2];
-#pragma unroll
-            for (int m = 0; m < 4; ++m) { const size_t off = (size_t)(row0 + ai * HALF + m * 16) * 1024 + col0;
-#pragma unroll
-                for (int bj = 0; bj < 2; ++bj)
-#pragma unroll
-                    for (int n = 0; n < 2; ++n) bs[m][bj][n] = *(const f32x4*)(base + off + bj * HALF + n * 16); }
+            if (bf) {
+#pragma unroll
+                for (int m = 0; m < 4; ++m) { const size_t off = (size_t)(row0 + ai * HALF + m * 16) * 1024 + col0;
+#pragma unroll
+                    for (int bj = 0; bj < 2; ++bj)
+#pragma unroll
+                        for (int n = 0; n < 2; ++n) bs[m][bj][n] = *(const f32x4*)(bf + off + bj * HALF + n * 4); }
+            } else {
+                u32x4 bw[4][2];
+#pragma unroll
+                for (int m = 0; m < 4; ++m) { const size_t off = (size_t)(row0 + ai * HALF + m * 16) * 1024 + col0;
+#pragma unroll
+                    for (int bj = 0; bj < 2; ++bj) bw[m][bj] = *(const u32x4*)(bb + off + bj * HALF); }
+#pragma unroll
+                for (int m = 0; m < 4; ++m)
+#pragma unroll
+                    for (int bj = 0; bj < 2; ++bj) { bs[m][bj][0] = (f32x4){bf_lo(bw[m][bj][0]), bf_hi(bw[m][bj][0]), bf_lo(bw[m][bj][1]), bf_hi(bw[m][bj][1])};
+                        bs[m][bj][1] = (f32x4){bf_lo(bw[m][bj][2]), bf_hi(bw[m][bj][2]), bf_lo(bw[m][bj][3]), bf_hi(bw[m][bj][3])}; }
+            }
             asm volatile("" ::: "memory");
 #pragma unroll
             for (int m = 0; m < 4; ++m) { const int row = row0 + ai * HALF + m * 16; const size_t off = (size_t)row * 1024 + col0; float ss = 0.f;
 #pragma unroll
-                for (int bj = 0; bj < 2; ++bj)
-#pragma unroll
-                    for (int n = 0; n < 2; ++n) { const f32x4 v = bs[m][bj][n] + acc[ai][bj][m][n] * alpha;
-                        *(f32x4*)(out + off + bj * HALF + n * 16) = v; ss += (v[0] * v[0] + v[1] * v[1]) + (v[2] * v[2] + v[3] * v[3]);
-                        if (xb) { u32x2 w; w.x = cvt_pk_bf16(v[0], v[1]); w.y = cvt_pk_bf16(v[2], v[3]); *(u32x2*)(xb + off + bj * HALF + n * 16) = w; } }
+                for (int bj = 0; bj < 2; ++bj) { const f32x4 v0 = bs[m][bj][0] + acc[ai][bj][m][0] * alpha, v1 = bs[m][bj][1] + acc[ai][bj][m][1] * alpha;
+                    ss += ((v0[0] * v0[0] + v0[1] * v0[1]) + (v0[2] * v0[2] + v0[3] * v0[3])) + ((v1[0] * v1[0] + v1[1] * v1[1]) + (v1[2] * v1[2] + v1[3] * v1[3]));
+                    if (of) { *(f32x4*)(of + off + bj * HALF) = v0; *(f32x4*)(of + off + bj * HALF + 4) = v1; }
+                    if (ob) { u32x4 w; w.x = cvt_pk_bf16(v0[0], v0[1]); w.y = cvt_pk_bf16(v0[2], v0[3]); w.z = cvt_pk_bf16(v1[0], v1[1]); w.w = cvt_pk_bf16(v1[2], v1[3]); *(u32x4*)(ob + off + bj * HALF) = w; } }
                 if (ssq) { ss += __shfl_xor(ss, 16); ss += __shfl_xor(ss, 32); if (fq == 0) ssq[(size_t)row * 16 + 4 * u.pn + wc] = ss; } }
             asm volatile("" ::: "memory");
         }
@@ -367,8 +379,12 @@
 template <int MODE> __device__ __forceinline__ void transpose_item(const float* W, int ldw, int K, int N, const float* ks, bf16_t* WT, LAS float* scr, int item, int lane) {
     const int nblk = N / 32, kb = item / nblk, nb = item % nblk, k0 = 64 * kb, n0 = 32 * nb;
     const int sc = src_col<MODE>(n0 + (lane & 31));
-#pragma unroll 8
-    for (int i = 0; i < 32; ++i) { const int kk = 2 * i + (lane >> 5); float v = 0.f; if (sc >= 0) v = W[(size_t)(k0 + kk) * ldw + sc]; if (ks) v *= ks[k0 + kk]; scr[kk * 33 + (lane & 31)] = v; }
+#pragma unroll
+    for (int i0 = 0; i0 < 32; i0 += 16) { float v[16];
+#pragma unroll
+        for (int i = 0; i < 16; ++i) { const int kk = 2 * (i0 + i) + (lane >> 5); v[i] = (sc >= 0) ? W[(size_t)(k0 + kk) * ldw + sc] : 0.f; }
+#pragma unroll
+        for (int i = 0; i < 16; ++i) { const int kk = 2 * (i0 + i) + (lane >> 5); float x = v[i]; if (ks) x *= ks[k0 + kk]; scr[kk * 33 + (lane & 31)] = x; } }
     LDS_WAIT(); asm volatile("" ::: "memory");
     const int c = lane & 7;
 #pragma unroll
@@ -400,15 +416,22 @@
         transpose_item<0>(a.in[16], 64, 128, 64, nullptr, (bf16_t*)(ws + WS_CW2V), scr, r, lane);
     }
     const float* x = a.in[0]; bf16_t* XB = (bf16_t*)(ws + WS_XB); float* SSQ = (float*)(ws + WS_SSQ);
-    for (int m = gw; m < MTOK; m += NGW) {
-        const f32x4* xr = (const f32x4*)(x + (size_t)m * DM) + lane; f32x4 v[4]; float s = 0.f;
-#pragma unroll
-        for (int j = 0; j < 4; ++j) { v[j] = xr[64 * j]; s += (v[j][0] * v[j][0] + v[j][1] * v[j][1]) + (v[j][2] * v[j][2] + v[j][3] * v[j][3]); }
-        s = wave_sum(s);
+    for (int m = gw; m < MTOK; m += 2 * NGW) {
+        const int m2 = m + NGW;
+        const f32x4* xr = (const f32x4*)(x + (size_t)m * DM) + lane; const f32x4* xr2 = (const f32x4*)(x + (size_t)(m2 < MTOK ? m2 : m) * DM) + lane; f32x4 v[4], w2[4]; float s = 0.f, s2 = 0.f;
+#pragma unroll
+        for (int j = 0; j < 4; ++j) { v[j] = xr[64 * j]; w2[j] = xr2[64 * j]; }
+#pragma unroll
+        for (int j = 0; j < 4; ++j) { s += (v[j][0] * v[j][0] + v[j][1] * v[j][1]) + (v[j][2] * v[j][2] + v[j][3] * v[j][3]); s2 += (w2[j][0] * w2[j][0] + w2[j][1] * w2[j][1]) + (w2[j][2] * w2[j][2] + w2[j][3] * w2[j][3]); }
+        s = wave_sum(s); s2 = wave_sum(s2);
         u32x2* o8 = (u32x2*)(XB + (size_t)m * DM) + lane;
 #pragma unroll
         for (int j = 0; j < 4; ++j) { u32x2 w; w.x = cvt_pk_bf16(v[j][0], v[j][1]); w.y = cvt_pk_bf16(v[j][2], v[j][3]); o8[64 * j] = w; }
         if (lane < 16) SSQ[(size_t)m * 16 + lane] = (lane == 0) ? s : 0.f;
+        if (m2 < MTOK) { u32x2* o82 = (u32x2*)(XB + (size_t)m2 * DM) + lane;
+#pragma unroll
+            for (int j = 0; j < 4; ++j) { u32x2 w; w.x = cvt_pk_bf16(w2[j][0], w2[j][1]); w.y = cvt_pk_bf16(w2[j][2], w2[j][3]); o82[64 * j] = w; }
+            if (lane < 16) SSQ[(size_t)m2 * 16 + lane] = (lane == 0) ? s2 : 0.f; }
     }
     { float* TAB = (float*)(ws + WS_TAB); const float* tbl = a.in[23];
       for (int i = gw * 64 + lane; i < 8 * 128; i += NGW * 64) { const int h = i >> 7, d = i & 127; TAB[i] = tbl[(int)T5_BUCKET[d] * 8 + h] * LOG2E; } }
@@ -433,10 +456,12 @@
         p0 = MFMA32(a0, qf[s], p0); p1 = MFMA32(a1, qf[s], p1); }
 }
 __device__ __forceinline__ void pv_tile(f32x16& o0, f32x16& o1, LAS const unsigned char* Vt, const bf16x8 (&pf)[4], int lane) {
-    LAS const unsigned char* vp = Vt + (4 * (lane >> 5) + ((lane & 15) >> 2)) * KVP + (16 * ((lane >> 4) & 1) + 4 * (lane & 3)) * 2;
+    const int q = (lane & 15) >> 2, swz = ((q >> 1) & 1) * 64;
+    LAS const unsigned char* vp0 = Vt + (4 * (lane >> 5) + q) * 128 + (((16 * ((lane >> 4) & 1) + 4 * (lane & 3)) * 2) ^ swz);
+    LAS const unsigned char* vp1 = Vt + (4 * (lane >> 5) + q) * 128 + (((16 * ((lane >> 4) & 1) + 4 * (lane & 3)) * 2 + 64) ^ swz);
 #pragma unroll
     for (int s = 0; s < 4; ++s) {
-        const s16x4 l0 = vtr(vp + (16 * s) * KVP), h0 = vtr(vp + (16 * s + 8) * KVP), l1 = vtr(vp + (16 * s) * KVP + 64), h1 = vtr(vp + (16 * s + 8) * KVP + 64);
+        const s16x4 l0 = vtr(vp0 + (16 * s) * 128), h0 = vtr(vp0 + (16 * s + 8) * 128), l1 = vtr(vp1 + (16 * s) * 128), h1 = vtr(vp1 + (16 * s + 8) * 128);
         const bf16x8 v0 = {l0[0], l0[1], l0[2], l0[3], h0[0], h0[1], h0[2], h0[3]}, v1 = {l1[0], l1[1], l1[2], l1[3], h1[0], h1[1], h1[2], h1[3]};
         o0 = MFMA32(v0, pf[s], o0); o1 = MFMA32(v1, pf[s], o1); }
 }
@@ -448,41 +473,46 @@
 }
 struct FState { f32x16 o0, o1; float m, l; };
 __device__ __forceinline__ void fstate_init(FState& st) { f32x16 z = {}; st.o0 = z; st.o1 = z; st.m = NEG; st.l = 0.f; }
+#define MX3(a, b, c) __builtin_fmaxf(__builtin_fmaxf((a), (b)), (c))
 __device__ __forceinline__ void softmax_pv(FState& st, f32x16& p0, f32x16& p1, LAS const unsigned char* Vt, int lane) {
-    float mx = fmaxf(p0[0], p1[0]);
-#pragma unroll
-    for (int r = 1; r < 16; ++r) mx = fmaxf(mx, fmaxf(p0[r], p1[r]));
-    mx = fmaxf(mx, __shfl_xor(mx, 32));
-    const float mn = fmaxf(st.m, mx), alpha = __builtin_amdgcn_exp2f(st.m - mn);
-    float sum = 0.f;
-#pragma unroll
-    for (int r = 0; r < 16; ++r) { const float e0 = (p0[r] > -1.0e29f) ? __builtin_amdgcn_exp2f(p0[r] - mn) : 0.f, e1 = (p1[r] > -1.0e29f) ? __builtin_amdgcn_exp2f(p1[r] - mn) : 0.f;
-        p0[r] = e0; p1[r] = e1; sum += e0 + e1; }
-    st.l = st.l * alpha + sum; st.m = mn; st.o0 *= alpha; st.o1 *= alpha;
+    float a = MX3(p0[0], p0[1], p1[0]), b = MX3(p0[2], p0[3], p1[1]); a = MX3(a, p1[2], p1[3]);
+#pragma unroll
+    for (int r = 4; r < 16; r += 4) { a = MX3(a, p0[r], p0[r + 1]); b = MX3(b, p0[r + 2], p0[r + 3]); a = MX3(a, p1[r], p1[r + 1]); b = MX3(b, p1[r + 2], p1[r + 3]); }
+    float mx = __builtin_fmaxf(a, b);
+    mx = __builtin_fmaxf(mx, __shfl_xor(mx, 32));
+    if (__any(mx > st.m + 8.0f)) {
+        const float mn = (mx > st.m + 8.0f) ? mx : st.m, alpha = __builtin_amdgcn_exp2f(st.m - mn);
+        st.l *= alpha; st.o0 *= alpha; st.o1 *= alpha; st.m = mn;
+    }
+    const float m = st.m; float s0 = 0.f, s1 = 0.f;
+#pragma unroll
+    for (int r = 0; r < 16; ++r) { p0[r] = __builtin_amdgcn_exp2f(p0[r] - m); p1[r] = __builtin_amdgcn_exp2f(p1[r] - m); s0 += p0[r]; s1 += p1[r]; }
+    st.l += s0 + s1;
     bf16x8 pf[4]; pack_p(pf, p0, p1);
     pv_tile(st.o0, st.o1, Vt, pf, lane);
 }
 __device__ __forceinline__ u32x4 tile_ld(const bf16_t* base, int pitch, int tid) { return *(const u32x4*)(base + (size_t)(tid >> 3) * pitch + (tid & 7) * 8); }
 __device__ __forceinline__ void tile_st(LAS unsigned char* T, u32x4 v, int tid) { *(LAS u32x4*)(T + (tid >> 3) * KVP + (tid & 7) * 16) = v; }
-
+__device__ __forceinline__ void tile_st_v(LAS unsigned char* T, u32x4 v, int tid) { const int row = tid >> 3; *(LAS u32x4*)(T + row * 128 + (((tid & 7) * 16) ^ (((row >> 1) & 1) * 64))) = v; }
+
+template <int MODE> __device__ __forceinline__ int pop_tile(unsigned& tiles) { int j; if (MODE == 2) { j = 31 - __builtin_clz(tiles); tiles &= ~(1u << j); } else { j = __builtin_ctz(tiles); tiles &= tiles - 1u; } return j; }
 template <int MODE> __device__ __forceinline__ void flash_loop(FState& st, unsigned tiles, const bf16_t* Kg, const bf16_t* Vg, int pitch, LAS unsigned char* kvb, const bf16x8 (&qf)[4],
                                                                LAS const float* aux, int t, int R0, unsigned selbits, int tq, int tid, int lane) {
     if (tiles == 0u) return;
     const int h = lane >> 5;
     int cur = 0;
-    { const int j0 = __builtin_ctz(tiles); const u32x4 k = tile_ld(Kg + (size_t)(64 * j0) * pitch, pitch, tid), v = tile_ld(Vg + (size_t)(64 * j0) * pitch, pitch, tid);
-      tile_st(kvb, k, tid); tile_st(kvb + KVT, v, tid); }
-    __syncthreads();
-    float cq = 0.f; if (MODE == 0) cq = aux[t];
-    while (tiles) {
-        const int j = __builtin_ctz(tiles); tiles &= tiles - 1u;
-        u32x4 kn = {}, vn = {};
-        if (tiles) { const int jn = __builtin_ctz(tiles); kn = tile_ld(Kg + (size_t)(64 * jn) * pitch, pitch, tid); vn = tile_ld(Vg + (size_t)(64 * jn) * pitch, pitch, tid); }
+    int j0 = pop_tile<MODE>(tiles), j1 = tiles ? pop_tile<MODE>(tiles) : -1;
+    { const u32x4 k = tile_ld(Kg + (size_t)(64 * j0) * pitch, pitch, tid), v = tile_ld(Vg + (size_t)(64 * j0) * pitch, pitch, tid);
+      tile_st(kvb, k, tid); tile_st_v(kvb + KVT, v, tid); }
+    u32x4 k1 = {}, v1 = {};
+    if (j1 >= 0) { k1 = tile_ld(Kg + (size_t)(64 * j1) * pitch, pitch, tid); v1 = tile_ld(Vg + (size_t)(64 * j1) * pitch, pitch, tid); }
+    __syncthreads();
+    for (;;) {
+        const int j = j0, j2 = tiles ? pop_tile<MODE>(tiles) : -1;
+        u32x4 k2 = {}, v2 = {};
+        if (j2 >= 0) { k2 = tile_ld(Kg + (size_t)(64 * j2) * pitch, pitch, tid); v2 = tile_ld(Vg + (size_t)(64 * j2) * pitch, pitch, tid); }
         LAS unsigned char* Kt = kvb + cur * 2 * KVT; LAS unsigned char* Vt = Kt + KVT;
-        bool act;
-        if (MODE == 0) act = (64 * j <= R0 + 31);
-        else if (MODE == 1) act = __any((selbits >> j) & 1u);
-        else act = true;
+        const bool act = (MODE == 0) ? (64 * j <= R0 + 31) : true;
         if (act) {
             f32x16 p0, p1; qk_tile(p0, p1, Kt, qf, lane);
             const int kb = 64 * j + 4 * h;
@@ -490,40 +520,38 @@
 #pragma unroll
                 for (int g4 = 0; g4 < 4; ++g4) { const f32x4 c0 = *(LAS const f32x4*)(aux + kb + 8 * g4), c1 = *(LAS const f32x4*)(aux + kb + 8 * g4 + 32);
 #pragma unroll
-                    for (int i = 0; i < 4; ++i) { p0[4 * g4 + i] += cq - c0[i]; p1[4 * g4 + i] += cq - c1[i]; } }
+                    for (int i = 0; i < 4; ++i) { p0[4 * g4 + i] += c0[i]; p1[4 * g4 + i] += c1[i]; } }
                 if (64 * j + 63 > R0) {
 #pragma unroll
                     for (int r = 0; r < 16; ++r) { const int kp = kb + (r & 3) + 8 * (r >> 2); if (kp > t) p0[r] = NEG; if (kp + 32 > t) p1[r] = NEG; } }
             } else {
-                if (j + 3 <= tq) { const float c31 = aux[127];
+                const bool sel = (MODE == 2) || ((selbits >> j) & 1u);
+                if (j + 3 <= tq) { const float c31 = sel ? aux[127 + 64] : NEG;
 #pragma unroll
                     for (int r = 0; r < 16; ++r) { p0[r] += c31; p1[r] += c31; }
-                } else {
-#pragma unroll
-                    for (int r = 0; r < 16; ++r) { const int d0 = t - (kb + (r & 3) + 8 * (r >> 2)), d1 = d0 - 32;
-                        p0[r] += aux[min(max(d0, 0), 127)]; p1[r] += aux[min(max(d1, 0), 127)]; }
+                } else { LAS const float* ab = aux + (t - kb + 1);
+#pragma unroll
+                    for (int r = 0; r < 16; ++r) { p0[r] += ab[63 - ((r & 3) + 8 * (r >> 2))]; p1[r] += ab[31 - ((r & 3) + 8 * (r >> 2))]; }
+                    if (MODE == 1 && !sel) {
+#pragma unroll
+                        for (int r = 0; r < 16; ++r) { p0[r] = NEG; p1[r] = NEG; } }
                 }
                 if (MODE == 1) {
-                    const bool sel = (selbits >> j) & 1u;
                     if (j == tq) {
 #pragma unroll
-                        for (int r = 0; r < 16; ++r) { const int kp = kb + (r & 3) + 8 * (r >> 2); if (!sel || kp > t) p0[r] = NEG; if (!sel || kp + 32 > t) p1[r] = NEG; }
-                    } else {
-#pragma unroll
-                        for (int r = 0; r < 16; ++r) { if (!sel) { p0[r] = NEG; p1[r] = NEG; } }
-                    }
+                        for (int r = 0; r < 16; ++r) { const int kp = kb + (r & 3) + 8 * (r >> 2); if (kp > t) p0[r] = NEG; if (kp + 32 > t) p1[r] = NEG; } }
                 } else {
                     if (j == tq || j + 8 == tq) {
 #pragma unroll
-                        for (int r = 0; r < 16; ++r) { const int d0 = t - (kb + (r & 3) + 8 * (r >> 2)), d1 = d0 - 32; if (d0 < 0 || d0 >= 512) p0[r] = NEG; if (d1 < 0 || d1 >= 512) p1[r] = NEG; }
-                    }
+                        for (int r = 0; r < 16; ++r) { const int d0 = t - (kb + (r & 3) + 8 * (r >> 2)), d1 = d0 - 32; if (d0 < 0 || d0 >= 512) p0[r] = NEG; if (d1 < 0 || d1 >= 512) p1[r] = NEG; } }
                 }
             }
             softmax_pv(st, p0, p1, Vt, lane);
         }
-        if (tiles) { LAS unsigned char* Kn = kvb + (cur ^ 1) * 2 * KVT; tile_st(Kn, kn, tid); tile_st(Kn + KVT, vn, tid); }
+        if (j1 >= 0) { LAS unsigned char* Kn = kvb + (cur ^ 1) * 2 * KVT; tile_st(Kn, k1, tid); tile_st_v(Kn + KVT, v1, tid); }
         __syncthreads();
-        cur ^= 1;
+        if (j1 < 0) break;
+        j0 = j1; j1 = j2; k1 = k2; v1 = v2; cur ^= 1;
     }
 }
 __device__ __forceinline__ void store_ot(bf16_t* orow, const f32x16& o0, const f32x16& o1, int h) {
@@ -585,7 +613,7 @@
 __device__ __forceinline__ void fox_unit(int b, int hh, int qb, const Args& a, LAS unsigned char* lds, int tid, int wave, int lane) {
     unsigned char* ws = a.ws;
     const bf16_t* QB = (const bf16_t*)(ws + WS_A + A_QB); const bf16_t* KB = (const bf16_t*)(ws + WS_A + A_KB); const bf16_t* VB = (const bf16_t*)(ws + WS_A + A_VB);
-    const float* LF = (const float*)(ws + WS_LF); bf16_t* OF = (bf16_t*)(ws + WS_XB + 32 * MiB);
+    const float* LF = (const float*)(ws + WS_LF); bf16_t* OF = (bf16_t*)(ws + WS_A + A_QB);
     LAS float* cum2 = (LAS float*)(lds + 4 * KVT); LAS float* wsum = (LAS float*)(lds + 4 * KVT + 8192);
     const int nrows = 256 * (qb + 1), h = lane >> 5;
     { float v[4];
@@ -601,7 +629,7 @@
       for (int i = 0; i < wave; ++i) base += wsum[i];
       const float excl = (tot - v[3]) + base;
 #pragma unroll
-      for (int i = 0; i < 4; ++i) cum2[4 * tid + i] = (v[i] + excl) * LOG2E;
+      for (int i = 0; i < 4; ++i) cum2[4 * tid + i] = (v[i] + excl) * (-LOG2E);
       __syncthreads(); }
     const int R0 = 256 * qb + 32 * wave, t = R0 + (lane & 31); const size_t row = (size_t)b * SEQ + t;
     bf16x8 qf[4];
@@ -623,25 +651,25 @@
     const bf16_t* KS = (const bf16_t*)(ws + WS_A + A_KS); const bf16_t* VS = (const bf16_t*)(ws + WS_A + A_VS);
     const bf16_t* KW = (const bf16_t*)(ws + WS_A + A_KW); const bf16_t* VW = (const bf16_t*)(ws + WS_A + A_VW);
     const bf16_t* KCM = (const bf16_t*)(ws + WS_KCMP) + (size_t)(b * 2 + g) * 128 * 64; const bf16_t* VCM = (const bf16_t*)(ws + WS_VCMP) + (size_t)(b * 2 + g) * 128 * 64;
-    const float* GA = (const float*)(ws + WS_GA); bf16_t* ON = (bf16_t*)(ws + WS_XB);
+    const float* GA = (const float*)(ws + WS_GA); bf16_t* ON = (bf16_t*)(ws + WS_A + A_QA);
     LAS unsigned char* cmpb = lds + NL_CMP;
     LAS float* imp = (LAS float*)(lds + NL_IMP);
     LAS unsigned* selm = (LAS unsigned*)(lds + NL_SEL); LAS unsigned* uni = (LAS unsigned*)(lds + NL_UNI);
     const int hr = wave >> 1, th = wave & 1, head = 4 * g + hr, h = lane >> 5, tl = 32 * th + (lane & 31), t = 64 * tq + tl;
     const size_t row = (size_t)b * SEQ + t;
-    LAS const float* tabh = (LAS const float*)(lds + NL_TAB) + 128 * head;
+    LAS const float* tabh = (LAS const float*)(lds + NL_TAB) + 320 * head;
     bf16x8 qf[4];
 #pragma unroll
     for (int s = 0; s < 4; ++s) qf[s] = *(const bf16x8*)(QA + row * 512 + head * 64 + 16 * s + 8 * h);
     const int nct = (4 * tq + 3 > 64) ? 2 : 1;
-    for (int i = 0; i < nct; ++i) { tile_st(cmpb + i * KVT, tile_ld(KCM + (size_t)i * 64 * 64, 64, tid), tid); tile_st(cmpb + (2 + i) * KVT, tile_ld(VCM + (size_t)i * 64 * 64, 64, tid), tid); }
+    for (int i = 0; i < nct; ++i) { tile_st(cmpb + i * KVT, tile_ld(KCM + (size_t)i * 64 * 64, 64, tid), tid); tile_st_v(cmpb + (2 + i) * KVT, tile_ld(VCM + (size_t)i * 64 * 64, 64, tid), tid); }
     if (tid == 0) uni[0] = 0u;
     __syncthreads();
     f32x16 acc0, acc1;
     {
 #define CMP_LOGITS(ti) do { qk_tile(p0, p1, cmpb + (ti) * KVT, qf, lane); \
             _Pragma("unroll") for (int r = 0; r < 16; ++r) { const int c = 64 * (ti) + crow(r, h); const int d0 = t - (16 * c + 31), d1 = d0 - 512; \
-                p0[r] = (d0 >= 0) ? p0[r] + tabh[min(d0, 127)] : NEG; p1[r] = (d1 >= 0) ? p1[r] + tabh[min(d1, 127)] : NEG; } } while (0)
+                p0[r] = (d0 >= 0) ? p0[r] + tabh[min(d0, 127) + 64] : NEG; p1[r] = (d1 >= 0) ? p1[r] + tabh[min(d1, 127) + 64] : NEG; } } while (0)
         f32x16 p0, p1; float mx = NEG, sum = 0.f;
 #define CMP_PASS1(ti) do { CMP_LOGITS(ti); float tm = fmaxf(p0[0], p1[0]); _Pragma("unroll") for (int r = 1; r < 16; ++r) tm = fmaxf(tm, fmaxf(p0[r], p1[r])); \
             tm = fmaxf(tm, __shfl_xor(tm, 32)); const float mn = fmaxf(mx, tm); float sacc = 0.f; \
@@ -777,7 +805,7 @@
     unsigned char* const ws = a.ws;
 #define P_XB ((bf16_t*)(ws + WS_XB))
 #define P_HB ((bf16_t*)(ws + WS_A))
-#define P_MERGED ((bf16_t*)(ws + WS_A))
+#define P_MERGED ((bf16_t*)(ws + WS_A + A_KB))
 #define P_SSQ ((float*)(ws + WS_SSQ))
 #define P_GM ((bf16_t*)(ws + WS_A + A_GM))
     const int lo = a.ph_lo, hi = a.ph_hi;
@@ -790,8 +818,8 @@
 #define OPAQUE_TID() int tid = MYTID(); asm volatile("" : "+v"(tid)); const int lane = tid & 63, wave = __builtin_amdgcn_readfirstlane(tid >> 6); (void)lane; (void)wave
 #define GEMM_SWIGLU(k, WOFF) if (IN(k)) { pg8::Gemm g{P_XB, (const bf16_t*)(ws + (WOFF)), MTOK, NUP, DM}; pg8::StaticOrder S; S.init(MTOK, NUP, G, bx); pg8::EpiSwiGLU E{P_HB, DFF, P_SSQ}; \
         pg8::gemm_phase<pg8::EpiSwiGLU, pg8::StaticOrder, true, true>(lds, g, S, E, MYTID()); }
-#define GEMM_RESID(k, APTR, WOFF, KDIM, BASE, ALPHA, XBP, SSQP) if (IN(k)) { pg8::Gemm g{(APTR), (const bf16_t*)(ws + (WOFF)), MTOK, DM, (KDIM)}; pg8::StaticOrder S; S.init(MTOK, DM, G, bx); \
-        pg8::EpiResid E{(BASE), a.out, (ALPHA), (XBP), (SSQP)}; pg8::gemm_phase<pg8::EpiResid, pg8::StaticOrder, true, true>(lds, g, S, E, MYTID()); }
+#define GEMM_RESID(k, APTR, WOFF, KDIM, BF, BB, OF, OB, ALPHA, SSQP) if (IN(k)) { pg8::Gemm g{(APTR), (const bf16_t*)(ws + (WOFF)), MTOK, DM, (KDIM)}; pg8::StaticOrder S; S.init(MTOK, DM, G, bx); \
+        pg8::EpiResid E{(BF), (BB), (OF), (OB), (ALPHA), (SSQP)}; pg8::gemm_phase<pg8::EpiResid, pg8::StaticOrder, true, true>(lds, g, S, E, MYTID()); }
 #define GEMM_GATE(k, APTR, WOFF, GOFF, FIRST) if (IN(k)) { pg8::Gemm g{(APTR), (const bf16_t*)(ws + (WOFF)), MTOK, DM, 512}; pg8::StaticOrder S; S.init(MTOK, DM, G, bx); \
         pg8::EpiGate E{P_MERGED, P_GM, (GOFF), (FIRST)}; pg8::gemm_phase<pg8::EpiGate, pg8::StaticOrder, true, true>(lds, g, S, E, MYTID()); }
     { volatile LAS unsigned* stw = (volatile LAS unsigned*)(lds + 131072); if (threadIdx.x == 0) { stw[0] = 0u; stw[1] = 0u; } __syncthreads(); }
@@ -800,7 +828,7 @@
     if (IN(0) && IN(1)) cg::this_grid().sync();
     GEMM_SWIGLU(1, WS_WUP1)
     SYNC_AFTER(1);
-    GEMM_RESID(2, P_HB, WS_WDN1, DFF, a.in[0], 0.5f, P_XB, P_SSQ)
+    GEMM_RESID(2, P_HB, WS_WDN1, DFF, a.in[0], (const bf16_t*)nullptr, (float*)nullptr, P_XB, 0.5f, P_SSQ)
     SYNC_AFTER(2);
     if (IN(3)) {
         pg8::Gemm g{P_XB, (const bf16_t*)(ws + WS_WIN), MTOK, NIN, DM}; pg8::StaticOrder S; S.init(MTOK, NIN, G, bx);
@@ -818,20 +846,20 @@
     }
     SYNC_AFTER(4);
     if (IN(5)) { OPAQUE_TID();
-        { const float* TAB = (const float*)(ws + WS_TAB); LAS float* tl = (LAS float*)(lds + NL_TAB); for (int i = tid; i < 1024; i += NTHREADS) tl[i] = TAB[i]; }
+        { const float* TAB = (const float*)(ws + WS_TAB); LAS float* tl = (LAS float*)(lds + NL_TAB); for (int i = tid; i < 8 * 320; i += NTHREADS) { const int hd = i / 320, d = i % 320 - 64; tl[i] = TAB[hd * 128 + min(max(d, 0), 127)]; } }
         __syncthreads();
         for (int U = vcu; U < 1024; U += G) { const int i = U >> 8, v = U & 255, bg = v >> 3, s = v & 7; const int tq = (i == 0) ? s : (i == 1) ? 15 - s : (i == 2) ? 16 + s : 31 - s;
             int tu = tid; asm volatile("" : "+v"(tu)); nsa_unit(bg >> 1, bg & 1, tq, a, lds, tu, wave, tu & 63); }
     }
     SYNC_AFTER(5);
-    GEMM_GATE(6, P_XB, WS_WON, 0, true)
-    GEMM_GATE(7, P_XB + (size_t)MTOK * 512, WS_WOF, 1024, false)
+    GEMM_GATE(6, (bf16_t*)(ws + WS_A + A_QA), WS_WON, 0, true)
+    GEMM_GATE(7, (bf16_t*)(ws + WS_A + A_QB), WS_WOF, 1024, false)
     SYNC_AFTER(7);
-    GEMM_RESID(8, P_MERGED, WS_WOUT, DM, a.out, 1.0f, P_XB, P_SSQ)
+    GEMM_RESID(8, P_MERGED, WS_WOUT, DM, (const float*)nullptr, P_XB, (float*)nullptr, P_XB, 1.0f, P_SSQ)
     SYNC_AFTER(8);
     GEMM_SWIGLU(9, WS_WUP2)
     SYNC_AFTER(9);
-    GEMM_RESID(10, P_HB, WS_WDN2, DFF, a.out, 0.5f, (bf16_t*)nullptr, (float*)nullptr)
+    GEMM_RESID(10, P_HB, WS_WDN2, DFF, (const float*)nullptr, P_XB, a.out, (bf16_t*)nullptr, 0.5f, (float*)nullptr)
 }
 
 extern "C" void kernel_launch(void* const* d_in, const int* in_sizes, int n_in, void* d_out, int out_size, void* d_ws, size_t ws_size, hipStream_t stream) {
```
